# Performance work log

Hardware: AMD Instinct MI355X
Metric: run time of the kernel (lower is better)

The kernel has to match this reference:

```python
"""Hybrid bidirectional backbone for a flow-matching generator over latent tokens.

Inputs:
  x      (BATCH, SEQ, D_MODEL)      noisy latent tokens, raster order over a grid of width GRID_W
  c      (BATCH, D_MODEL)           per-sample conditioning vector (timestep + pooled condition)
  ctx    (BATCH, CTX_LEN, D_MODEL)  context tokens (un-noised prefix through the same trunk)
  c_ctx  (D_MODEL,)                 learned conditioning vector for context tokens
  plus per-layer parameters stacked on a leading DEPTH axis.
Output: (BATCH, SEQ, D_MODEL) latent stream after DEPTH layers.

Each layer: macaron half-step SwiGLU -> parallel mixer (bidirectional chunkwise mLSTM,
bidirectional RG-LRU, bidirectional chunked gated DeltaNet over the column-major grid order)
merged by per-channel sigmoid gates -> macaron half-step SwiGLU. Every sub-layer uses sandwich
RMSNorm and adaLN shift/scale/gate. Context tokens read only context; latent recurrent scans start
from the final context state of the same direction.
"""
import math
import jax
import jax.numpy as jnp
from jax import lax
import numpy as np

D_MODEL = 1024
BATCH = 4
SEQ = 4096
DEPTH = 4

GRID_W = 64
CTX_LEN = 256
EPS = 1e-6
N_BRANCH = 3
BRANCH_W = D_MODEL // 2
N_MOD = 9
D_FF = ((8 * D_MODEL // 3 + 255) // 256) * 256
CONV_W = 4
CONV_LEFT = 2
ML_HEADS = 4
ML_DV = BRANCH_W // ML_HEADS
ML_DK = ML_DV // 2
ML_QK = ML_HEADS * ML_DK
ML_V = BRANCH_W
ML_CHUNK = 64
LRU_WIDTH = BRANCH_W
LRU_BLOCKS = 8
LRU_BLOCK = LRU_WIDTH // LRU_BLOCKS
LRU_C = 8.0
DN_HEADS = 4
DN_DV = BRANCH_W // DN_HEADS
DN_DK = DN_DV
DN_K = DN_HEADS * DN_DK
DN_V = BRANCH_W
DN_CHUNK = 64
IN_WIDTHS = (ML_QK, ML_QK, ML_V, ML_V, 4 * ML_HEADS,
             LRU_WIDTH, LRU_WIDTH,
             DN_K, DN_K, DN_V, DN_V, 4 * DN_HEADS,
             N_BRANCH * D_MODEL)
D_IN = sum(IN_WIDTHS)


def rmsnorm(x, g):
    x32 = x.astype(jnp.float32)
    y = x32 * lax.rsqrt(jnp.mean(x32 * x32, axis=-1, keepdims=True) + EPS)
    return (y * g.astype(jnp.float32)).astype(x.dtype)


def l2norm(x):
    x32 = x.astype(jnp.float32)
    return (x32 * lax.rsqrt(jnp.sum(x32 * x32, axis=-1, keepdims=True) + EPS)).astype(x.dtype)


def modulate(x, g, shift, scale):
    return rmsnorm(x, g) * (1 + scale) + shift


def centred_conv(x, w):
    L = x.shape[1]
    xp = jnp.pad(x, ((0, 0), (CONV_LEFT, CONV_W - 1 - CONV_LEFT), (0, 0)))
    return sum(xp[:, j:j + L] * w[j] for j in range(CONV_W))


def to_chunks(a, T):
    B, L = a.shape[:2]
    return jnp.moveaxis(a.reshape((B, L // T, T) + a.shape[2:]), 1, 0)


def from_chunks(a):
    nc, B, T = a.shape[:3]
    return jnp.moveaxis(a, 0, 1).reshape((B, nc * T) + a.shape[3:])


def to_colmajor(a):
    B, S = a.shape[:2]
    rows = S // GRID_W
    a = a.reshape((B, rows, GRID_W) + a.shape[2:])
    return jnp.swapaxes(a, 1, 2).reshape((B, S) + a.shape[3:])


def from_colmajor(a):
    B, S = a.shape[:2]
    rows = S // GRID_W
    a = a.reshape((B, GRID_W, rows) + a.shape[2:])
    return jnp.swapaxes(a, 1, 2).reshape((B, S) + a.shape[3:])


def bidir_prefix(scan_fn, ctx_f, ctx_b, lat_f, lat_b, init):
    flip = lambda t: tuple(jnp.flip(a, axis=1) for a in t)
    st_f, yc_f = scan_fn(ctx_f, init)
    _, yl_f = scan_fn(lat_f, st_f)
    st_b, yc_b = scan_fn(flip(ctx_b), init)
    _, yl_b = scan_fn(flip(lat_b), st_b)
    return yc_f + jnp.flip(yc_b, axis=1), yl_f + jnp.flip(yl_b, axis=1)


def mlstm_scan(inp, state):
    dtype = inp[0].dtype
    q, k, v, ig, fg = (a.astype(jnp.float32) for a in inp)
    T = ML_CHUNK
    causal = jnp.tril(jnp.ones((T, T), dtype=bool))

    def step(carry, blk):
        C, n, m = carry
        qc, kc, vc, ic, fc = blk
        b = jnp.cumsum(jax.nn.log_sigmoid(fc), axis=1)
        logD = b[:, :, None, :] - b[:, None, :, :] + ic[:, None, :, :]
        logD = jnp.where(causal[None, :, :, None], logD, -jnp.inf)
        inter = b + m[:, None, :]
        m_t = jnp.maximum(inter, jnp.max(logD, axis=2))
        w_in = jnp.exp(inter - m_t)
        s = jnp.einsum('bthd,bshd->btsh', qc, kc) * jnp.exp(logD - m_t[:, :, None, :])
        num = jnp.einsum('btsh,bshv->bthv', s, vc) + w_in[..., None] * jnp.einsum('bthd,bhdv->bthv', qc, C)
        den = jnp.sum(s, axis=2) + w_in * jnp.einsum('bthd,bhd->bth', qc, n)
        h = num / jnp.maximum(jnp.abs(den), jnp.exp(-m_t))[..., None]
        bT = b[:, -1]
        log_ws = bT[:, None, :] - b + ic
        m_new = jnp.maximum(bT + m, jnp.max(log_ws, axis=1))
        ws = jnp.exp(log_ws - m_new[:, None, :])
        dec = jnp.exp(bT + m - m_new)
        C = dec[..., None, None] * C + jnp.einsum('bth,bthd,bthv->bhdv', ws, kc, vc)
        n = dec[..., None] * n + jnp.einsum('bth,bthd->bhd', ws, kc)
        return (C, n, m_new), h

    state, h = lax.scan(step, state, tuple(to_chunks(a, T) for a in (q, k, v, ig, fg)))
    return state, from_chunks(h).astype(dtype)


def _mlstm_prep(q, k, v, gt, gate_b):
    B, L, _ = q.shape
    q = q.reshape(B, L, ML_HEADS, ML_DK) * (ML_DK ** -0.5)
    k = k.reshape(B, L, ML_HEADS, ML_DK)
    v = v.reshape(B, L, ML_HEADS, ML_DV)
    gt = gt.reshape(B, L, 4, ML_HEADS) + gate_b
    return (q, k, v, gt[:, :, 0], gt[:, :, 2]), (q, k, v, gt[:, :, 1], gt[:, :, 3])


def _mlstm_out(h, o, norm_g):
    B, L = h.shape[:2]
    h = rmsnorm(h, norm_g.reshape(ML_HEADS, ML_DV)).reshape(B, L, ML_V)
    return h * jax.nn.sigmoid(o)


def mlstm_branch(pc, pl, gate_b, norm_g, with_ctx_out):
    fc, bc = _mlstm_prep(pc[0], pc[1], pc[2], pc[4], gate_b)
    fl, bl = _mlstm_prep(pl[0], pl[1], pl[2], pl[4], gate_b)
    B = pl[0].shape[0]
    init = (jnp.zeros((B, ML_HEADS, ML_DK, ML_DV), jnp.float32),
            jnp.zeros((B, ML_HEADS, ML_DK), jnp.float32),
            jnp.zeros((B, ML_HEADS), jnp.float32))
    hc, hl = bidir_prefix(mlstm_scan, fc, bc, fl, bl, init)
    yc = _mlstm_out(hc, pc[3], norm_g) if with_ctx_out else None
    return yc, _mlstm_out(hl, pl[3], norm_g)


def blockdiag(x, w):
    B, L, C = x.shape
    return jnp.einsum('blni,nij->blnj', x.reshape(B, L, LRU_BLOCKS, LRU_BLOCK), w).reshape(B, L, C)


def lru_scan(inp, h0):
    dtype = inp[1].dtype
    log_a, bx = (a.astype(jnp.float32) for a in inp)
    a = jnp.exp(log_a)
    bx = bx.at[:, 0].add(a[:, 0] * h0)
    comb = lambda l, r: (l[0] * r[0], r[0] * l[1] + r[1])
    _, h = lax.associative_scan(comb, (a, bx), axis=1)
    return h[:, -1], h.astype(dtype)


def _lru_prep(xb, conv_w, conv_b, w_a, b_a, w_x, b_x, lam):
    xc = centred_conv(xb, conv_w) + conv_b

    def direction(d):
        r = jax.nn.sigmoid(blockdiag(xc, w_a[d]) + b_a[d])
        i = jax.nn.sigmoid(blockdiag(xc, w_x[d]) + b_x[d])
        log_a = -LRU_C * jax.nn.softplus(-lam[d]) * r
        return (log_a, jnp.sqrt(-jnp.expm1(2 * log_a)) * (i * xc))

    return direction(0), direction(1)


def lru_branch(pc, pl, conv_w, conv_b, w_a, b_a, w_x, b_x, lam, with_ctx_out):
    fc, bc = _lru_prep(pc[0], conv_w, conv_b, w_a, b_a, w_x, b_x, lam)
    fl, bl = _lru_prep(pl[0], conv_w, conv_b, w_a, b_a, w_x, b_x, lam)
    init = jnp.zeros((pl[0].shape[0], LRU_WIDTH), jnp.float32)
    hc, hl = bidir_prefix(lru_scan, fc, bc, fl, bl, init)
    yc = hc * jax.nn.gelu(pc[1]) if with_ctx_out else None
    return yc, hl * jax.nn.gelu(pl[1])


def gdn_scan(inp, S0):
    dtype = inp[0].dtype
    q, k, v, g, beta = (a.astype(jnp.float32) for a in inp)
    T = DN_CHUNK
    incl = jnp.tril(jnp.ones((T, T), dtype=bool))
    strict = jnp.tril(jnp.ones((T, T), dtype=bool), -1)
    eye = jnp.eye(T, dtype=jnp.float32)

    def step(S, blk):
        qc, kc, vc, gc, bc = blk
        qc, kc, vc = (jnp.swapaxes(a, 1, 2) for a in (qc, kc, vc))
        gc, bc = jnp.swapaxes(gc, 1, 2), jnp.swapaxes(bc, 1, 2)
        G = jnp.cumsum(gc, axis=-1)
        diff = G[..., :, None] - G[..., None, :]
        gam = jnp.where(incl, jnp.exp(jnp.where(incl, diff, 0.0)), 0.0)
        A = jnp.where(strict, bc[..., :, None] * jnp.einsum('bhtd,bhsd->bhts', kc, kc) * gam, 0.0)
        rhs = jnp.concatenate([bc[..., None] * vc, bc[..., None] * kc * jnp.exp(G)[..., None]], axis=-1)
        sol = lax.linalg.triangular_solve(eye + A, rhs, left_side=True, lower=True, unit_diagonal=True)
        u, w = sol[..., :DN_DV], sol[..., DN_DV:]
        vnew = u - jnp.einsum('bhtk,bhkv->bhtv', w, S)
        o = (jnp.exp(G)[..., None] * jnp.einsum('bhtk,bhkv->bhtv', qc, S)
             + jnp.einsum('bhts,bhsv->bhtv', jnp.einsum('bhtk,bhsk->bhts', qc, kc) * gam, vnew))
        GT = G[..., -1]
        S = (jnp.exp(GT)[..., None, None] * S
             + jnp.einsum('bhs,bhsk,bhsv->bhkv', jnp.exp(GT[..., None] - G), kc, vnew))
        return S, jnp.swapaxes(o, 1, 2)

    S, o = lax.scan(step, S0, tuple(to_chunks(a, T) for a in (q, k, v, g, beta)))
    return S, from_chunks(o).astype(dtype)


def _gdn_prep(q, k, v, ba, conv_w, a_log, dt_bias):
    B, L, _ = q.shape
    qkv = jax.nn.silu(centred_conv(jnp.concatenate([q, k, v], axis=-1), conv_w))
    q, k, v = jnp.split(qkv, [DN_K, 2 * DN_K], axis=-1)
    q = l2norm(q.reshape(B, L, DN_HEADS, DN_DK)) * (DN_DK ** -0.5)
    k = l2norm(k.reshape(B, L, DN_HEADS, DN_DK))
    v = v.reshape(B, L, DN_HEADS, DN_DV)
    ba = ba.reshape(B, L, 4, DN_HEADS).astype(jnp.float32)
    beta = jax.nn.sigmoid(ba[:, :, 0:2])
    g = -jnp.exp(a_log.astype(jnp.float32)) * jax.nn.softplus(ba[:, :, 2:4] + dt_bias.astype(jnp.float32))
    return (q, k, v, g[:, :, 0], beta[:, :, 0]), (q, k, v, g[:, :, 1], beta[:, :, 1])


def _gdn_out(o, z, norm_g):
    B, L = o.shape[:2]
    z = z.reshape(B, L, DN_HEADS, DN_DV)
    return (rmsnorm(o, norm_g) * jax.nn.silu(z)).reshape(B, L, DN_V)


def dn_branch(pc, pl, conv_w, a_log, dt_bias, norm_g, with_ctx_out):
    fc, bc = _gdn_prep(pc[0], pc[1], pc[2], pc[4], conv_w, a_log, dt_bias)
    fl, bl = _gdn_prep(to_colmajor(pl[0]), to_colmajor(pl[1]), to_colmajor(pl[2]), to_colmajor(pl[4]),
                       conv_w, a_log, dt_bias)
    init = jnp.zeros((pl[0].shape[0], DN_HEADS, DN_DK, DN_DV), jnp.float32)
    oc, ol = bidir_prefix(gdn_scan, fc, bc, fl, bl, init)
    yc = _gdn_out(oc, pc[3], norm_g) if with_ctx_out else None
    return yc, _gdn_out(from_colmajor(ol), pl[3], norm_g)


def _split_in(p):
    idx = np.cumsum(IN_WIDTHS)[:-1].tolist()
    return jnp.split(p, idx, axis=-1)


def merge(ys, gate_cols, w_branch, w_out):
    B, L, _ = gate_cols.shape
    gates = jax.nn.sigmoid(gate_cols.reshape(B, L, N_BRANCH, D_MODEL))
    proj = jnp.einsum('blnc,ncd->blnd', jnp.stack(ys, axis=2), w_branch)
    return jnp.sum(gates * proj, axis=2) @ w_out


def mixer(hc, hl, w_in, ml_gate_b, ml_norm_g, lru_conv_w, lru_conv_b, lru_w_a, lru_b_a, lru_w_x, lru_b_x,
          lru_lambda, dn_conv_w, dn_a_log, dn_dt_bias, dn_norm_g, w_branch, w_out, with_ctx_out):
    sc = _split_in(hc @ w_in)
    sl = _split_in(hl @ w_in)
    ml_c, ml_l = mlstm_branch(sc[0:5], sl[0:5], ml_gate_b, ml_norm_g, with_ctx_out)
    lr_c, lr_l = lru_branch(sc[5:7], sl[5:7], lru_conv_w, lru_conv_b, lru_w_a, lru_b_a, lru_w_x, lru_b_x,
                            lru_lambda, with_ctx_out)
    dn_c, dn_l = dn_branch(sc[7:12], sl[7:12], dn_conv_w, dn_a_log, dn_dt_bias, dn_norm_g, with_ctx_out)
    yl = merge((ml_l, lr_l, dn_l), sl[12], w_branch, w_out)
    yc = merge((ml_c, lr_c, dn_c), sc[12], w_branch, w_out) if with_ctx_out else None
    return yc, yl


def ffn_sub(x, mod, j, g_pre, g_post, w_gu, w_down):
    h = modulate(x, g_pre, mod[:, 3 * j], mod[:, 3 * j + 1])
    gu = h @ w_gu
    y = (jax.nn.silu(gu[..., :D_FF]) * gu[..., D_FF:]) @ w_down
    return x + 0.5 * mod[:, 3 * j + 2] * rmsnorm(y, g_post)


def setup_inputs(seed: int = 0) -> dict:
    key = jax.random.key(seed)
    ks = jax.random.split(key, 32)
    f32 = jnp.float32
    nrm = lambda i, shape, s: jax.random.normal(ks[i], shape, f32) * s
    x = nrm(0, (BATCH, SEQ, D_MODEL), 1.0)
    c = nrm(1, (BATCH, D_MODEL), 1.0)
    ctx = nrm(2, (BATCH, CTX_LEN, D_MODEL), 1.0)
    c_ctx = nrm(3, (D_MODEL,), 1.0)
    w_mod = nrm(4, (DEPTH, D_MODEL, N_MOD * D_MODEL), D_MODEL ** -0.5)
    b_mod = nrm(5, (DEPTH, N_MOD * D_MODEL), 0.02)
    norm_g = 1.0 + nrm(6, (DEPTH, 6, D_MODEL), 0.02)
    ffn_w_gu = nrm(7, (DEPTH, 2, D_MODEL, 2 * D_FF), D_MODEL ** -0.5)
    ffn_w_down = nrm(8, (DEPTH, 2, D_FF, D_MODEL), D_FF ** -0.5)
    w_in = nrm(9, (DEPTH, D_MODEL, D_IN), D_MODEL ** -0.5)
    ig_b = -2.0 + nrm(10, (DEPTH, 2, ML_HEADS), 0.1)
    fg_b = jnp.linspace(3.0, 6.0, ML_HEADS, dtype=f32) + nrm(11, (DEPTH, 2, ML_HEADS), 0.1)
    ml_gate_b = jnp.concatenate([ig_b, fg_b], axis=1)
    ml_norm_g = 1.0 + nrm(12, (DEPTH, ML_V), 0.02)
    lru_conv_w = nrm(13, (DEPTH, CONV_W, LRU_WIDTH), CONV_W ** -0.5)
    lru_conv_b = nrm(14, (DEPTH, LRU_WIDTH), 0.02)
    lru_w_a = nrm(15, (DEPTH, 2, LRU_BLOCKS, LRU_BLOCK, LRU_BLOCK), LRU_BLOCK ** -0.5)
    lru_b_a = nrm(16, (DEPTH, 2, LRU_WIDTH), 0.02)
    lru_w_x = nrm(17, (DEPTH, 2, LRU_BLOCKS, LRU_BLOCK, LRU_BLOCK), LRU_BLOCK ** -0.5)
    lru_b_x = nrm(18, (DEPTH, 2, LRU_WIDTH), 0.02)
    u = jax.random.uniform(ks[19], (DEPTH, 2, LRU_WIDTH), f32, 0.9, 0.999)
    sig = u ** (1.0 / LRU_C)
    lru_lambda = jnp.log(sig) - jnp.log1p(-sig)
    dn_conv_w = nrm(20, (DEPTH, CONV_W, 2 * DN_K + DN_V), CONV_W ** -0.5)
    dn_a_log = jnp.log(jax.random.uniform(ks[21], (DEPTH, 2, DN_HEADS), f32, 1.0, 16.0))
    dt = jnp.exp(jax.random.uniform(ks[22], (DEPTH, 2, DN_HEADS), f32, math.log(1e-3), math.log(0.1)))
    dn_dt_bias = dt + jnp.log(-jnp.expm1(-dt))
    dn_norm_g = 1.0 + nrm(23, (DEPTH, DN_DV), 0.02)
    w_branch = nrm(24, (DEPTH, N_BRANCH, BRANCH_W, D_MODEL), BRANCH_W ** -0.5)
    w_out = nrm(25, (DEPTH, D_MODEL, D_MODEL), D_MODEL ** -0.5)
    return {"x": x, "c": c, "ctx": ctx, "c_ctx": c_ctx, "w_mod": w_mod, "b_mod": b_mod,
            "norm_g": norm_g, "ffn_w_gu": ffn_w_gu, "ffn_w_down": ffn_w_down, "w_in": w_in,
            "ml_gate_b": ml_gate_b, "ml_norm_g": ml_norm_g, "lru_conv_w": lru_conv_w,
            "lru_conv_b": lru_conv_b, "lru_w_a": lru_w_a, "lru_b_a": lru_b_a, "lru_w_x": lru_w_x,
            "lru_b_x": lru_b_x, "lru_lambda": lru_lambda, "dn_conv_w": dn_conv_w,
            "dn_a_log": dn_a_log, "dn_dt_bias": dn_dt_bias, "dn_norm_g": dn_norm_g,
            "w_branch": w_branch, "w_out": w_out}


def reference(x, c, ctx, c_ctx, w_mod, b_mod, norm_g, ffn_w_gu, ffn_w_down, w_in, ml_gate_b, ml_norm_g,
              lru_conv_w, lru_conv_b, lru_w_a, lru_b_a, lru_w_x, lru_b_x, lru_lambda, dn_conv_w,
              dn_a_log, dn_dt_bias, dn_norm_g, w_branch, w_out):
    B = x.shape[0]
    z = ctx
    for l in range(DEPTH):
        last = l == DEPTH - 1
        mod_l = (jax.nn.silu(c) @ w_mod[l] + b_mod[l]).reshape(B, N_MOD, 1, D_MODEL)
        mod_c = (jax.nn.silu(c_ctx) @ w_mod[l] + b_mod[l]).reshape(1, N_MOD, 1, D_MODEL)
        x = ffn_sub(x, mod_l, 0, norm_g[l, 0], norm_g[l, 1], ffn_w_gu[l, 0], ffn_w_down[l, 0])
        z = ffn_sub(z, mod_c, 0, norm_g[l, 0], norm_g[l, 1], ffn_w_gu[l, 0], ffn_w_down[l, 0])
        hl = modulate(x, norm_g[l, 2], mod_l[:, 3], mod_l[:, 4])
        hc = modulate(z, norm_g[l, 2], mod_c[:, 3], mod_c[:, 4])
        yc, yl = mixer(hc, hl, w_in[l], ml_gate_b[l], ml_norm_g[l], lru_conv_w[l], lru_conv_b[l],
                       lru_w_a[l], lru_b_a[l], lru_w_x[l], lru_b_x[l], lru_lambda[l], dn_conv_w[l],
                       dn_a_log[l], dn_dt_bias[l], dn_norm_g[l], w_branch[l], w_out[l], not last)
        x = x + mod_l[:, 5] * rmsnorm(yl, norm_g[l, 3])
        x = ffn_sub(x, mod_l, 2, norm_g[l, 4], norm_g[l, 5], ffn_w_gu[l, 1], ffn_w_down[l, 1])
        if not last:
            z = z + mod_c[:, 5] * rmsnorm(yc, norm_g[l, 3])
            z = ffn_sub(z, mod_c, 2, norm_g[l, 4], norm_g[l, 5], ffn_w_gu[l, 1], ffn_w_down[l, 1])
    return x
```

## Files before the change

### kernel.hip

```cpp
#include <hip/hip_runtime.h>
#include <hip/hip_cooperative_groups.h>
#include <cstdio>
namespace cg = cooperative_groups;

#define LAS __attribute__((address_space(3)))
#define DEVI __device__ __forceinline__
typedef unsigned short bf16_t;
typedef short bf16x8 __attribute__((ext_vector_type(8)));
typedef float f32x4 __attribute__((ext_vector_type(4)));
typedef float f32x2 __attribute__((ext_vector_type(2)));
typedef unsigned u32x4 __attribute__((ext_vector_type(4)));
typedef unsigned u32x2 __attribute__((ext_vector_type(2)));

constexpr int D = 1024, NBATCH = 4, SEQ = 4096, CTXL = 256, DEPTH = 4, DFF = 2816, DINP = 7936;
constexpr int MLAT = NBATCH * SEQ, MTOT = MLAT + NBATCH * CTXL;
constexpr int NCH = 68;
constexpr int C_MLQ = 0, C_MLK = 256, C_MLV = 512, C_MLO = 1024, C_MLG = 1536, C_LRX = 1552, C_LRY = 2064,
              C_DNQ = 2576, C_DNZ = 4112, C_DNBA = 4624, C_GATE = 4640, C_END = 7712;
constexpr float EPS = 1e-6f;

constexpr size_t SZ_WGU = (size_t)2 * DFF * D * 2, SZ_WDN = (size_t)D * DFF * 2;
constexpr size_t WS_MOD = 16384;
constexpr size_t WS_WGU = 1u << 20;
constexpr size_t WS_WDN = WS_WGU + 2 * SZ_WGU;
constexpr size_t WS_WIN = WS_WDN + 2 * SZ_WDN;
constexpr size_t WS_WBR = WS_WIN + (size_t)DINP * D * 2;
constexpr size_t WS_WOUT = WS_WBR + (size_t)3 * D * 512 * 2;
constexpr size_t WS_WLRU = WS_WOUT + (size_t)D * D * 2;
constexpr size_t WS_X = WS_WLRU + (size_t)32 * 64 * 64 * 2;
constexpr size_t WS_H = WS_X + (size_t)MTOT * D * 4;
constexpr size_t WS_Y = WS_H + (size_t)MTOT * D * 2;
constexpr size_t WS_P = WS_Y + (size_t)MTOT * D * 4;
constexpr size_t WS_GU = WS_P + (size_t)MTOT * DINP * 2;
constexpr size_t WS_GB = WS_GU + (size_t)2176 * 64 * 128 * 2;
constexpr size_t WS_GN = WS_GB + (size_t)2176 * 128 * 128 * 2;
constexpr size_t WS_SM = WS_GN + (size_t)2176 * 128 * 128 * 2;
constexpr size_t SM_GDEC = 0, SM_MN = 16384, SM_MSC = SM_MN + 2176 * 64 * 4, SM_MM = SM_MSC + 2176 * 8, SM_LAGG = SM_MM + 2176 * 4 + 1024;
constexpr size_t WS_YC = WS_SM + SM_LAGG + (size_t)2 * 4 * NCH * 512 * 2 * 4 + 4096;
constexpr size_t WS_END = WS_YC + (size_t)1024 * D * 4;
constexpr int LDS_BYTES = 155648;
constexpr int REP_GU = 1, REP_DN = 1, REP_DNC = 1, REP_GEMM = 1, REP_PREP = 1, REP_PREPSEQ = 1, REP_CVT = 1, REP_GDNP = 1, REP_MLP = 1, REP_LRU0 = 1;

struct Params { const float* in[25]; float* out; unsigned char* ws; };
struct PW { unsigned char* ws; };

#define CAS __attribute__((address_space(4)))
DEVI const float* pin(int i) { const CAS char* k = (const CAS char*)__builtin_amdgcn_kernarg_segment_ptr(); return *(const float* const volatile CAS*)(k + 8 * i); }
DEVI int opaque(int v) { asm volatile("" : "+v"(v)); return v; }
DEVI unsigned char* opq(unsigned char* p) { unsigned v = (unsigned)(size_t)(LAS unsigned char*)p; asm volatile("" : "+s"(v)); return (unsigned char*)(LAS unsigned char*)(size_t)v; }
DEVI LAS unsigned char* opql(LAS unsigned char* p) { unsigned v = (unsigned)(size_t)p; asm volatile("" : "+s"(v)); return (LAS unsigned char*)(size_t)v; }
DEVI unsigned char* opq64(unsigned char* p) { unsigned long long v = (unsigned long long)p; asm volatile("" : "+s"(v)); return (unsigned char*)v; }
#define MYTID opaque(wv * 64 + (int)__builtin_amdgcn_mbcnt_hi(~0u, __builtin_amdgcn_mbcnt_lo(~0u, 0u)))
DEVI float bf2f(bf16_t v) { return __uint_as_float(((unsigned)v) << 16); }
DEVI unsigned f2bf(float f) { unsigned u = __float_as_uint(f); return (u + 0x7fffu + ((u >> 16) & 1u)) >> 16; }
DEVI unsigned pk2(float lo, float hi) { return f2bf(lo) | (f2bf(hi) << 16); }
DEVI float sigm(float x) { return __builtin_amdgcn_rcpf(1.f + __expf(-x)); }
DEVI float silu(float x) { return x * sigm(x); }
DEVI float softplus(float x) { return x > 20.f ? x : log1pf(__expf(x)); }
DEVI float logsig(float x) { return fminf(x, 0.f) - log1pf(__expf(-fabsf(x))); }
DEVI float gelu_t(float x) { float u = 0.7978845608f * (x + 0.044715f * x * x * x); float e = __expf(2.f * u); return x * (1.f - __builtin_amdgcn_rcpf(e + 1.f)); }
DEVI float wsum(float v) { for (int o = 32; o > 0; o >>= 1) v += __shfl_xor(v, o, 64); return v; }
DEVI float wmax(float v) { for (int o = 32; o > 0; o >>= 1) v = fmaxf(v, __shfl_xor(v, o, 64)); return v; }
DEVI void unpack8(u32x4 r, float* f) {
    f[0] = __uint_as_float(r[0] << 16); f[1] = __uint_as_float(r[0] & 0xffff0000u); f[2] = __uint_as_float(r[1] << 16); f[3] = __uint_as_float(r[1] & 0xffff0000u);
    f[4] = __uint_as_float(r[2] << 16); f[5] = __uint_as_float(r[2] & 0xffff0000u); f[6] = __uint_as_float(r[3] << 16); f[7] = __uint_as_float(r[3] & 0xffff0000u);
}
DEVI u32x4 pack8(const float* f) { u32x4 r; r[0] = pk2(f[0], f[1]); r[1] = pk2(f[2], f[3]); r[2] = pk2(f[4], f[5]); r[3] = pk2(f[6], f[7]); return r; }
DEVI bf16x8 ldfrag(const bf16_t* base, int ld, int row0, int k0, int lane) { return *(const bf16x8*)(base + (row0 + (lane & 15)) * ld + k0 + (lane >> 4) * 8); }
#define MFMA16(a, b, c) __builtin_amdgcn_mfma_f32_16x16x32_bf16(a, b, c, 0, 0, 0)

namespace pg8 {
constexpr int BM = 256, BK = 64, HALF = 128, HTB = HALF * BK * 2, NXCD = 8, WGM = 8;
DEVI int lds_byte(int r, int c) { const int st = (r >> 4) * 2 + (c >> 5), rr = r & 15, cc = c & 31, ob = rr * 64 + cc * 2; return st * 1024 + (ob ^ (((ob >> 9) & 1) << 5)); }
DEVI void stage_rc(int b, int& R, int& C) { const int st = b / 1024, sb = b % 1024, swz = sb ^ (((sb >> 9) & 1) << 5); R = (st >> 1) * 16 + swz / 64; C = (st & 1) * 32 + (swz % 64) / 2; }
DEVI int perm32(int rho) { const int n = rho >> 4, i = rho & 15; return 8 * (i >> 2) + 4 * n + (i & 3); }
struct Unit { int pm, pn, z; };
struct Gemm { const bf16_t* A; const bf16_t* Bt; int nM, nN, K, lda, nz, zA0, zA1, zA2, zB; int ldb, zAstep; };
struct Order {
    int nM, nN, nwg, G, c, nz, pm0, spread;
    DEVI void init(int nM_, int nN_, int nz_, int G_, int c_, int pm0_ = 0, int spread_ = 0) { nM = nM_; nN = nN_; nwg = nM * nN; G = G_; c = c_; nz = nz_; pm0 = pm0_; spread = spread_; }
    DEVI bool next(int i, Unit& u) const {
        int ti = i, z = 0; long L;
        if (spread) { L = (long)i * G + c; if (L >= (long)nwg * nz) return false; z = (int)(L / nwg); L -= (long)z * nwg; }
        else { if (nz == 3) { ti = i / 3; z = i - ti * 3; } L = (long)ti * G + c; if (L >= nwg) return false; }
        int wgid = (int)L; { const int q = nwg / NXCD, r = nwg % NXCD, xcd = wgid % NXCD, off = wgid / NXCD; wgid = (xcd < r ? xcd * (q + 1) : r * (q + 1) + (xcd - r) * q) + off; }
        const int nig = WGM * nN, gid = wgid / nig, fm = gid * WGM, gsz = (nM - fm) < WGM ? (nM - fm) : WGM;
        u.pm = pm0 + fm + ((wgid % nig) % gsz); u.pn = (wgid % nig) / gsz; u.z = z; return true;
    }
};

template <class Epi>
DEVI void gemm_phase(LAS unsigned char* lds_in, const Gemm g, const Order& S, const Epi& E, int wv) {
    LAS unsigned char* lds = opql(lds_in);
    const int tid = MYTID, wid = __builtin_amdgcn_readfirstlane(tid >> 6), lane = tid & 63, wr = wid >> 2, wc = wid & 3, fr = lane & 15, fq = lane >> 4;
    const int K = g.K, nt = K / BK, lda = g.lda, ldb = g.ldb;
    unsigned voffA[2], voffB[2];
#pragma unroll
    for (int i = 0; i < 2; ++i) { int R, C; stage_rc(tid * 16 + i * 8192, R, C); const int Rb = Epi::PERM ? ((R & ~31) + perm32(R & 31)) : R;
        voffA[i] = (unsigned)(R * lda + C) * 2u; voffB[i] = (unsigned)(Rb * ldb + C) * 2u; }
    const size_t kstep = (size_t)(BK * 2);
    const size_t hstepA = (size_t)HALF * lda * 2, hstepB = (size_t)HALF * ldb * 2;
    const unsigned ldsw = (unsigned)wid * 1024u;
    const int aoff = lds_byte(wr * 64 + fr, fq * 8), boff = lds_byte(wc * 32 + fr, fq * 8);
#define PG8_SA(b, h) (((b) * 2 + (h)) * HTB)
#define PG8_SB(b, h) ((4 + (b) * 2 + (h)) * HTB)
#define PG8_STAGE(bufoff, gbase, voff) do { _Pragma("unroll") for (int _i = 0; _i < 2; ++_i) \
        __builtin_amdgcn_global_load_lds((const unsigned*)((const char*)(gbase) + (voff)[_i]), (LAS unsigned*)(lds + (bufoff) + ldsw + _i * 8192), 16, 0, 0); } while (0)
#define PG8_LDA(dst, b, h) do { _Pragma("unroll") for (int m = 0; m < 4; ++m) _Pragma("unroll") for (int k = 0; k < 2; ++k) dst[m][k] = *(const LAS bf16x8*)(lds + PG8_SA(b, h) + aoff + m * 2048 + k * 1024); } while (0)
#define PG8_LDB(dst, b, h) do { _Pragma("unroll") for (int n = 0; n < 2; ++n) _Pragma("unroll") for (int k = 0; k < 2; ++k) dst[n][k] = *(const LAS bf16x8*)(lds + PG8_SB(b, h) + boff + n * 2048 + k * 1024); } while (0)
#define PG8_MMA(ai, bj, At, Bt) do { __builtin_amdgcn_s_setprio(1); _Pragma("unroll") for (int m = 0; m < 4; ++m) _Pragma("unroll") for (int n = 0; n < 2; ++n) _Pragma("unroll") for (int k = 0; k < 2; ++k) \
        acc[ai][bj][m][n] = __builtin_amdgcn_mfma_f32_16x16x32_bf16(Bt[n][k], At[m][k], acc[ai][bj][m][n], 0, 0, 0); __builtin_amdgcn_s_setprio(0); } while (0)
#define PG8_WAIT_V(n) asm volatile("s_waitcnt vmcnt(" #n ")" ::: "memory")
#define PG8_WAIT_L(n) asm volatile("s_waitcnt lgkmcnt(" #n ")" ::: "memory")
#define PG8_BAR __builtin_amdgcn_s_barrier()
#define PG8_SCHED __builtin_amdgcn_sched_barrier(0)
#define PG8_PA(u) ((const char*)g.A + ((size_t)(g.nz == 3 ? ((u).z == 0 ? g.zA0 : ((u).z == 1 ? g.zA1 : g.zA2)) : (u).z * g.zAstep) + (size_t)(u).pm * BM * lda) * 2)
#define PG8_PB(u) ((const char*)g.Bt + ((size_t)(u).z * g.zB + (size_t)(u).pn * BM * ldb) * 2)
    Unit cur, nxt; int ui = 0;
    if (!S.next(0, cur)) return;
    f32x4 acc[2][2][4][2];
#pragma unroll
    for (int a = 0; a < 2; ++a)
#pragma unroll
        for (int b = 0; b < 2; ++b)
#pragma unroll
            for (int m = 0; m < 4; ++m)
#pragma unroll
                for (int n = 0; n < 2; ++n) acc[a][b][m][n] = (f32x4){0.f, 0.f, 0.f, 0.f};
    bf16x8 At[4][2], B0[2][2], B1[2][2];
    const char* cA = PG8_PA(cur); const char* cB = PG8_PB(cur);
    PG8_STAGE(PG8_SB(0, 0), cB, voffB); PG8_STAGE(PG8_SA(0, 0), cA, voffA); PG8_STAGE(PG8_SB(0, 1), cB + hstepB, voffB); PG8_STAGE(PG8_SA(0, 1), cA + hstepA, voffA);
    if (wr == 1) PG8_BAR;
    PG8_WAIT_V(4); PG8_BAR;
    PG8_STAGE(PG8_SB(1, 0), cB + kstep, voffB); PG8_STAGE(PG8_SA(1, 0), cA + kstep, voffA); PG8_STAGE(PG8_SB(1, 1), cB + hstepB + kstep, voffB);
    PG8_WAIT_V(6); PG8_BAR;
    for (;;) {
        const bool has_next = S.next(ui + 1, nxt);
        const char* nA = has_next ? PG8_PA(nxt) : cA; const char* nB = has_next ? PG8_PB(nxt) : cB;
        for (int t = 0; t < nt; t += 2) {
            const bool last = (t == nt - 2);
            const char* a1 = cA + (size_t)(t + 1) * kstep;
            const char* a2 = last ? nA : cA + (size_t)(t + 2) * kstep; const char* b2 = last ? nB : cB + (size_t)(t + 2) * kstep;
            const char* a3 = a2 + kstep; const char* b3 = b2 + kstep;
            PG8_LDB(B0, 0, 0); PG8_SCHED; PG8_LDA(At, 0, 0); PG8_STAGE(PG8_SA(1, 1), a1 + hstepA, voffA);
            PG8_WAIT_L(8); PG8_BAR; PG8_WAIT_L(0); PG8_MMA(0, 0, At, B0); PG8_BAR; PG8_SCHED;
            PG8_LDB(B1, 0, 1); PG8_STAGE(PG8_SB(0, 0), b2, voffB);
            PG8_BAR; PG8_WAIT_L(0); PG8_MMA(0, 1, At, B1); PG8_BAR;
            PG8_LDA(At, 0, 1); PG8_STAGE(PG8_SA(0, 0), a2, voffA);
            PG8_BAR; PG8_WAIT_L(0); PG8_MMA(1, 0, At, B0); PG8_BAR; PG8_SCHED;
            PG8_STAGE(PG8_SB(0, 1), b2 + hstepB, voffB);
            PG8_WAIT_V(6); PG8_BAR; PG8_MMA(1, 1, At, B1); PG8_BAR;
            PG8_LDB(B0, 1, 0); PG8_SCHED; PG8_LDA(At, 1, 0); PG8_STAGE(PG8_SA(0, 1), a2 + hstepA, voffA);
            PG8_WAIT_L(8); PG8_BAR; PG8_WAIT_L(0); PG8_MMA(0, 0, At, B0); PG8_BAR; PG8_SCHED;
            PG8_LDB(B1, 1, 1); PG8_STAGE(PG8_SB(1, 0), b3, voffB);
            PG8_BAR; PG8_WAIT_L(0); PG8_MMA(0, 1, At, B1); PG8_BAR;
            PG8_LDA(At, 1, 1); PG8_STAGE(PG8_SA(1, 0), a3, voffA);
            PG8_BAR; PG8_WAIT_L(0); PG8_MMA(1, 0, At, B0); PG8_BAR; PG8_SCHED;
            PG8_STAGE(PG8_SB(1, 1), b3 + hstepB, voffB);
            PG8_WAIT_V(6); PG8_BAR; PG8_MMA(1, 1, At, B1); PG8_BAR;
        }
        E(acc, cur, wr, wc, fr, fq);
        if (!has_next) break;
#pragma unroll
        for (int a = 0; a < 2; ++a)
#pragma unroll
            for (int b = 0; b < 2; ++b)
#pragma unroll
                for (int m = 0; m < 4; ++m)
#pragma unroll
                    for (int n = 0; n < 2; ++n) acc[a][b][m][n] = (f32x4){0.f, 0.f, 0.f, 0.f};
        cur = nxt; cA = nA; cB = nB; ++ui;
    }
    PG8_WAIT_V(0);
    if (wr == 0) PG8_BAR;
    PG8_BAR;
#undef PG8_SA
#undef PG8_SB
#undef PG8_STAGE
#undef PG8_LDA
#undef PG8_LDB
#undef PG8_MMA
#undef PG8_WAIT_V
#undef PG8_WAIT_L
#undef PG8_BAR
#undef PG8_SCHED
#undef PG8_PA
#undef PG8_PB
}

struct EpiF32 {
    static constexpr bool PERM = false;
    float* C; int ldc; int row_base; size_t zstride;
    DEVI void operator()(const f32x4 (&acc)[2][2][4][2], const Unit& u, int wr, int wc, int fr, int fq) const {
        const int row0 = u.pm * BM + wr * 64 + fr - row_base, col0 = u.pn * BM + wc * 32 + 4 * fq;
#pragma unroll
        for (int ai = 0; ai < 2; ++ai)
#pragma unroll
            for (int m = 0; m < 4; ++m) { float* rowp = C + (size_t)u.z * zstride + (size_t)(row0 + ai * HALF + m * 16) * ldc + col0;
#pragma unroll
                for (int bj = 0; bj < 2; ++bj)
#pragma unroll
                    for (int n = 0; n < 2; ++n) *(f32x4*)(rowp + bj * HALF + n * 16) = acc[ai][bj][m][n]; }
    }
};
struct EpiAtomic {
    static constexpr bool PERM = false;
    float* C; int ldc; int row_base;
    DEVI void operator()(const f32x4 (&acc)[2][2][4][2], const Unit& u, int wr, int wc, int fr, int fq) const {
        const int row0 = u.pm * BM + wr * 64 + fr - row_base, col0 = u.pn * BM + wc * 32 + 4 * fq;
#pragma unroll
        for (int ai = 0; ai < 2; ++ai)
#pragma unroll
            for (int m = 0; m < 4; ++m) { float* rowp = C + (size_t)(row0 + ai * HALF + m * 16) * ldc + col0;
#pragma unroll
                for (int bj = 0; bj < 2; ++bj)
#pragma unroll
                    for (int n = 0; n < 2; ++n)
#pragma unroll
                        for (int e = 0; e < 4; ++e) __hip_atomic_fetch_add(rowp + bj * HALF + n * 16 + e, acc[ai][bj][m][n][e], __ATOMIC_RELAXED, __HIP_MEMORY_SCOPE_AGENT); }
    }
};
struct EpiSwiGLU {
    static constexpr bool PERM = false;
    bf16_t* O; int ldc;
    DEVI void operator()(const f32x4 (&acc)[2][2][4][2], const Unit& u, int wr, int wc, int fr, int fq) const {
        const int row0 = u.pm * BM + wr * 64 + fr, col0 = u.pn * 128 + wc * 32 + 8 * fq;
#pragma unroll
        for (int ai = 0; ai < 2; ++ai)
#pragma unroll
            for (int m = 0; m < 4; ++m) {
                float v[8];
#pragma unroll
                for (int bj = 0; bj < 2; ++bj)
#pragma unroll
                    for (int i = 0; i < 4; ++i) { const float gt = acc[ai][bj][m][0][i], up = acc[ai][bj][m][1][i]; v[bj * 4 + i] = silu(gt) * up; }
                *(u32x4*)(O + (size_t)(row0 + ai * HALF + m * 16) * ldc + col0) = pack8(v);
            }
    }
};
struct EpiInProj {
    static constexpr bool PERM = true;
    bf16_t* O; int ldc;
    DEVI void operator()(const f32x4 (&acc)[2][2][4][2], const Unit& u, int wr, int wc, int fr, int fq) const {
        const int row0 = u.pm * BM + wr * 64 + fr;
#pragma unroll
        for (int bj = 0; bj < 2; ++bj) {
            const int c0 = u.pn * BM + bj * HALF + wc * 32 + 8 * fq;
            int kind = 0;
            if (c0 >= C_MLO && c0 < C_MLG) kind = 1; else if (c0 >= C_LRY && c0 < C_DNQ) kind = 2; else if (c0 >= C_DNZ && c0 < C_DNBA) kind = 3; else if (c0 >= C_GATE) kind = 1;
#define INPROJ_STORE(FN) _Pragma("unroll") for (int ai = 0; ai < 2; ++ai) _Pragma("unroll") for (int m = 0; m < 4; ++m) { float v[8]; \
                _Pragma("unroll") for (int n = 0; n < 2; ++n) _Pragma("unroll") for (int i = 0; i < 4; ++i) { const float x = acc[ai][bj][m][n][i]; v[n * 4 + i] = FN; } \
                *(u32x4*)(O + (size_t)(row0 + ai * HALF + m * 16) * ldc + c0) = pack8(v); }
            if (kind == 0) { INPROJ_STORE(x) } else if (kind == 1) { INPROJ_STORE(sigm(x)) } else if (kind == 2) { INPROJ_STORE(gelu_t(x)) } else { INPROJ_STORE(silu(x)) }
#undef INPROJ_STORE
        }
    }
};
struct EpiBranch {
    static constexpr bool PERM = false;
    const bf16_t* P; float* T; bf16_t* U;
    DEVI void operator()(const f32x4 (&acc)[2][2][4][2], const Unit& u, int wr, int wc, int fr, int fq) const {
        const int row0 = u.pm * BM + wr * 64 + fr, col0 = u.pn * BM + wc * 32 + 4 * fq; const int z = u.z;
#pragma unroll
        for (int ai = 0; ai < 2; ++ai)
#pragma unroll
            for (int m = 0; m < 4; ++m) { const size_t row = (size_t)(row0 + ai * HALF + m * 16);
#pragma unroll
                for (int bj = 0; bj < 2; ++bj)
#pragma unroll
                    for (int n = 0; n < 2; ++n) { const int col = col0 + bj * HALF + n * 16;
                        const u32x2 gr = *(const u32x2*)(P + row * DINP + C_GATE + z * D + col);
                        f32x4 a = acc[ai][bj][m][n];
                        a[0] *= __uint_as_float(gr[0] << 16); a[1] *= __uint_as_float(gr[0] & 0xffff0000u); a[2] *= __uint_as_float(gr[1] << 16); a[3] *= __uint_as_float(gr[1] & 0xffff0000u);
                        float* tp = T + row * D + col;
                        if (z == 0) *(f32x4*)tp = a;
                        else if (z == 1) { f32x4 o = *(f32x4*)tp; *(f32x4*)tp = o + a; }
                        else { f32x4 o = *(f32x4*)tp; o = o + a; u32x2 w; w[0] = pk2(o[0], o[1]); w[1] = pk2(o[2], o[3]); *(u32x2*)(U + row * D + col) = w; }
                    } }
    }
};
}

DEVI int tok_row(bool gdn, int dir, int b, int c, int t) {
    if (c < 4) { int p = c * 64 + t; if (dir) p = 255 - p; return MLAT + b * 256 + p; }
    int p = (c - 4) * 64 + t; if (dir) p = 4095 - p;
    const int s = gdn ? ((p & 63) * 64 + (p >> 6)) : p;
    return b * 4096 + s;
}
DEVI int pos_row(bool gdn, int b, bool isctx, int p) {
    if (isctx) { if (p < 0 || p >= 256) return -1; return MLAT + b * 256 + p; }
    if (p < 0 || p >= 4096) return -1;
    const int s = gdn ? ((p & 63) * 64 + (p >> 6)) : p;
    return b * 4096 + s;
}
DEVI int dir_chunk(int dir, int j) { return dir ? (j < 4 ? 3 - j : 71 - j) : j; }

DEVI int gu_rowmap(int s) {
    const int n = s >= DFF ? 1 : 0, a = s - n * DFF, pn = a >> 7, r = a & 127, wc = r >> 5, fq = (r >> 3) & 3, bj = (r >> 2) & 1, i = r & 3;
    return 256 * pn + 128 * bj + 32 * wc + 16 * n + 4 * fq + i;
}
DEVI void cvt_tile(const float* src, int ldsrc, int Nvalid, int k0, int n0, bf16_t* dst, int lddst, int mode, float* buf, int lane) {
#pragma unroll 4
    for (int it = 0; it < 16; ++it) {
        const int row = it * 4 + (lane >> 4), c4 = (lane & 15) * 4;
        f32x4 v = (f32x4){0.f, 0.f, 0.f, 0.f};
        if (n0 + c4 < Nvalid) v = *(const f32x4*)(src + (size_t)(k0 + row) * ldsrc + n0 + c4);
        float* bp = buf + row * 65 + c4; bp[0] = v[0]; bp[1] = v[1]; bp[2] = v[2]; bp[3] = v[3];
    }
    asm volatile("s_waitcnt lgkmcnt(0)" ::: "memory"); __builtin_amdgcn_wave_barrier();
#pragma unroll 2
    for (int it = 0; it < 8; ++it) {
        const int nc = it * 8 + (lane >> 3), kk = (lane & 7) * 8;
        float f[8];
#pragma unroll
        for (int e = 0; e < 8; ++e) f[e] = buf[(kk + e) * 65 + nc];
        const int drow = mode == 1 ? gu_rowmap(n0 + nc) : (n0 + nc);
        *(u32x4*)(dst + (size_t)drow * lddst + k0 + kk) = pack8(f);
    }
    asm volatile("s_waitcnt lgkmcnt(0)" ::: "memory"); __builtin_amdgcn_wave_barrier();
}
DEVI void convert_phase(const PW& pw0, int l, unsigned char* shm_in, int gwave, int nwaves, int wid, int lane) {
    const PW p{opq64(pw0.ws)};
    unsigned char* shm = opq(shm_in);
    float* buf = (float*)shm + wid * (64 * 65);
    unsigned char* ws = p.ws;
    for (int t = gwave; t < 6880; t += nwaves) {
        int r = t;
        if (r < 2816) { const int f = r / 1408; r -= f * 1408; const int kt = r / 88, ntl = r % 88;
            cvt_tile(pin(7) + ((size_t)(l * 2 + f)) * D * 2 * DFF, 2 * DFF, 2 * DFF, kt * 64, ntl * 64, (bf16_t*)(ws + WS_WGU + f * SZ_WGU), D, 1, buf, lane); continue; }
        r -= 2816;
        if (r < 1408) { const int f = r / 704; r -= f * 704; const int kt = r / 16, ntl = r % 16;
            cvt_tile(pin(8) + ((size_t)(l * 2 + f)) * DFF * D, D, D, kt * 64, ntl * 64, (bf16_t*)(ws + WS_WDN + f * SZ_WDN), DFF, 0, buf, lane); continue; }
        r -= 1408;
        if (r < 1984) { const int kt = r / 124, ntl = r % 124;
            cvt_tile(pin(9) + (size_t)l * D * C_END, C_END, C_END, kt * 64, ntl * 64, (bf16_t*)(ws + WS_WIN), D, 0, buf, lane); continue; }
        r -= 1984;
        if (r < 384) { const int n = r / 128; r -= n * 128; const int kt = r / 16, ntl = r % 16;
            cvt_tile(pin(23) + ((size_t)(l * 3 + n)) * 512 * D, D, D, kt * 64, ntl * 64, (bf16_t*)(ws + WS_WBR) + (size_t)n * D * 512, 512, 0, buf, lane); continue; }
        r -= 384;
        if (r < 256) { const int kt = r / 16, ntl = r % 16;
            cvt_tile(pin(24) + (size_t)l * D * D, D, D, kt * 64, ntl * 64, (bf16_t*)(ws + WS_WOUT), D, 0, buf, lane); continue; }
        r -= 256;
        { const int gate = r >> 4, dn = r & 15;
            cvt_tile(pin(gate ? 16 : 14) + ((size_t)l * 16 + dn) * 4096, 64, 64, 0, 0, (bf16_t*)(ws + WS_WLRU) + (size_t)(gate * 16 + dn) * 4096, 64, 0, buf, lane); }
    }
}

DEVI void mod_phase(const PW& pw0, unsigned char* shm_in, int wv) {
    const PW p{opq64(pw0.ws)};
    unsigned char* shm = opq(shm_in);
    float* sC = (float*)shm;
    float* red = sC + 5 * 1024;
    const int tid = MYTID;
    __syncthreads();
    for (int i = tid; i < 5 * 1024; i += 512) { const int v = i >> 10, k = i & 1023; const float x = v < 4 ? pin(1)[v * 1024 + k] : pin(3)[k]; sC[i] = silu(x); }
    __syncthreads();
    float* MOD = (float*)(p.ws + WS_MOD);
    const int cgp = tid & 15, is = tid >> 4;
    for (int task = blockIdx.x; task < DEPTH * 144; task += gridDim.x) {
        const int l = task / 144, col0 = (task % 144) * 64;
        float acc[5][4];
#pragma unroll
        for (int v = 0; v < 5; ++v)
#pragma unroll
            for (int e = 0; e < 4; ++e) acc[v][e] = 0.f;
        const float* wp = pin(4) + ((size_t)l * 1024 + is * 32) * 9216 + col0 + cgp * 4;
#pragma unroll 8
        for (int r = 0; r < 32; ++r) {
            const f32x4 w = *(const f32x4*)(wp + (size_t)r * 9216);
#pragma unroll
            for (int v = 0; v < 5; ++v) { const float s = sC[v * 1024 + is * 32 + r];
#pragma unroll
                for (int e = 0; e < 4; ++e) acc[v][e] += s * w[e]; }
        }
#pragma unroll
        for (int v = 0; v < 5; ++v)
#pragma unroll
            for (int e = 0; e < 4; ++e) red[tid * 20 + v * 4 + e] = acc[v][e];
        __syncthreads();
        if (tid < 320) { const int v = tid >> 6, c = tid & 63; float s = 0.f;
            for (int k = 0; k < 32; ++k) s += red[(k * 16 + (c >> 2)) * 20 + v * 4 + (c & 3)];
            MOD[((size_t)(l * 5 + v)) * 9216 + col0 + c] = s + pin(5)[(size_t)l * 9216 + col0 + c]; }
        __syncthreads();
    }
}

DEVI void rowwise_phase(const PW& pw0, int mode, int nrows, int l, int kgate, float coef, int gpost_i, int ln, int gpre_i, int kshift, int nzc, int gwave, int nwaves, int lane) {
    const PW p{opq64(pw0.ws)};
    float* X = (float*)(p.ws + WS_X); const float* Y0 = (const float*)(p.ws + WS_Y); const float* YC = (const float*)(p.ws + WS_GB); bf16_t* H = (bf16_t*)(p.ws + WS_H);
    const float* MOD = (const float*)(p.ws + WS_MOD);
    for (int row = gwave; row < nrows; row += nwaves) {
        const int v = row < MLAT ? (row >> 12) : 4;
        f32x4 x[4];
        if (mode == 0) {
            const float* src = row < MLAT ? pin(0) + (size_t)row * D : pin(2) + (size_t)(row - MLAT) * D;
#pragma unroll
            for (int i = 0; i < 4; ++i) x[i] = *(const f32x4*)(src + lane * 4 + 256 * i);
        } else {
            f32x4 y[4]; float ss = 0.f;
            const float* Y = row < MLAT ? Y0 + (size_t)row * D : YC + (size_t)(row - MLAT) * D;
            if (row >= MLAT) {
#pragma unroll
                for (int ih = 0; ih < 2; ++ih) {
                    f32x4 t[11][2];
#pragma unroll
                    for (int z = 0; z < 11; ++z)
#pragma unroll
                        for (int i2 = 0; i2 < 2; ++i2) t[z][i2] = z < nzc ? *(const f32x4*)(Y + (size_t)z * 1024 * D + lane * 4 + 256 * (ih * 2 + i2)) : (f32x4){0.f, 0.f, 0.f, 0.f};
#pragma unroll
                    for (int i2 = 0; i2 < 2; ++i2) { f32x4 a = t[0][i2];
#pragma unroll
                        for (int z = 1; z < 11; ++z) a = a + t[z][i2];
                        y[ih * 2 + i2] = a; }
                }
            }
#pragma unroll
            for (int i = 0; i < 4; ++i) { if (row < MLAT) y[i] = *(const f32x4*)(Y + lane * 4 + 256 * i); x[i] = *(const f32x4*)(X + (size_t)row * D + lane * 4 + 256 * i); }
#pragma unroll
            for (int i = 0; i < 4; ++i) ss += y[i][0] * y[i][0] + y[i][1] * y[i][1] + y[i][2] * y[i][2] + y[i][3] * y[i][3];
            ss = wsum(ss); const float rs = rsqrtf(ss * (1.f / D) + EPS) * coef;
            const float* gp = pin(6) + ((size_t)l * 6 + gpost_i) * D; const float* gt = MOD + ((size_t)(l * 5 + v) * 9 + kgate) * D;
#pragma unroll
            for (int i = 0; i < 4; ++i) { const f32x4 g = *(const f32x4*)(gp + lane * 4 + 256 * i), m = *(const f32x4*)(gt + lane * 4 + 256 * i);
                x[i] = x[i] + m * (y[i] * rs * g); }
        }
        if (mode == 2) {
#pragma unroll
            for (int i = 0; i < 4; ++i) *(f32x4*)((float*)pin(25) + (size_t)row * D + lane * 4 + 256 * i) = x[i];
            continue;
        }
#pragma unroll
        for (int i = 0; i < 4; ++i) *(f32x4*)(X + (size_t)row * D + lane * 4 + 256 * i) = x[i];
        float ss = 0.f;
#pragma unroll
        for (int i = 0; i < 4; ++i) ss += x[i][0] * x[i][0] + x[i][1] * x[i][1] + x[i][2] * x[i][2] + x[i][3] * x[i][3];
        ss = wsum(ss); const float rs = rsqrtf(ss * (1.f / D) + EPS);
        const float* gp = pin(6) + ((size_t)ln * 6 + gpre_i) * D; const float* sh = MOD + ((size_t)(ln * 5 + v) * 9 + kshift) * D; const float* sc = sh + D;
#pragma unroll
        for (int i = 0; i < 4; ++i) { const f32x4 g = *(const f32x4*)(gp + lane * 4 + 256 * i), a = *(const f32x4*)(sh + lane * 4 + 256 * i), s = *(const f32x4*)(sc + lane * 4 + 256 * i);
            const f32x4 h = x[i] * rs * g * (s + 1.f) + a; u32x2 w; w[0] = pk2(h[0], h[1]); w[1] = pk2(h[2], h[3]);
            *(u32x2*)(H + (size_t)row * D + lane * 4 + 256 * i) = w; }
    }
}

DEVI void gdn_load(const bf16_t* P, const float* convw, int b, int c, int h, int dir, int want, bf16_t* sQ, bf16_t* sK, bf16_t* sKT, bf16_t* sVT, int tid) {
    const bool isctx = c < 4;
#pragma unroll
    for (int r = 0; r < 6; ++r) {
        const int task = tid + 512 * r, seg = r >> 1, rem = task & 1023, t = rem >> 4, cgp = rem & 15;
        if (seg == 0 && !(want & 1)) continue;
        if (seg == 1 && !(want & 6)) continue;
        if (seg == 2 && !(want & 8)) continue;
        int p = (isctx ? c : c - 4) * 64 + t; if (dir) p = (isctx ? 255 : 4095) - p;
        const int ch = seg * 512 + h * 128 + cgp * 8;
        float a[8];
#pragma unroll
        for (int e = 0; e < 8; ++e) a[e] = 0.f;
#pragma unroll
        for (int j = 0; j < 4; ++j) {
            const int row = pos_row(true, b, isctx, p + j - 2);
            if (row >= 0) {
                const u32x4 raw = *(const u32x4*)(P + (size_t)row * DINP + C_DNQ + ch); float x[8]; unpack8(raw, x);
                const f32x4 w0 = *(const f32x4*)(convw + j * 1536 + ch), w1 = *(const f32x4*)(convw + j * 1536 + ch + 4);
                a[0] += w0[0] * x[0]; a[1] += w0[1] * x[1]; a[2] += w0[2] * x[2]; a[3] += w0[3] * x[3];
                a[4] += w1[0] * x[4]; a[5] += w1[1] * x[5]; a[6] += w1[2] * x[6]; a[7] += w1[3] * x[7];
            }
        }
        float ss = 0.f;
#pragma unroll
        for (int e = 0; e < 8; ++e) { a[e] = silu(a[e]); ss += a[e] * a[e]; }
        if (seg < 2) {
            ss += __shfl_xor(ss, 1, 64); ss += __shfl_xor(ss, 2, 64); ss += __shfl_xor(ss, 4, 64); ss += __shfl_xor(ss, 8, 64);
            float inv = rsqrtf(ss + EPS); if (seg == 0) inv *= 0.08838834764831845f;
#pragma unroll
            for (int e = 0; e < 8; ++e) a[e] *= inv;
        }
        if (seg == 0) *(u32x4*)(sQ + t * 136 + cgp * 8) = pack8(a);
        else if (seg == 1) {
            if (want & 2) *(u32x4*)(sK + t * 136 + cgp * 8) = pack8(a);
            if (want & 4) {
#pragma unroll
                for (int e = 0; e < 8; ++e) sKT[(cgp * 8 + e) * 72 + t] = (bf16_t)f2bf(a[e]); }
        } else {
#pragma unroll
            for (int e = 0; e < 8; ++e) sVT[(cgp * 8 + e) * 72 + t] = (bf16_t)f2bf(a[e]);
        }
    }
}
DEVI void gdn_gates(const PW& p, const bf16_t* P, int l, int b, int c, int h, int dir, float* sc, int lane) {
    const int row = tok_row(true, dir, b, c, lane);
    const float bb = bf2f(P[(size_t)row * DINP + C_DNBA + dir * 4 + h]), aa = bf2f(P[(size_t)row * DINP + C_DNBA + 8 + dir * 4 + h]);
    const float beta = sigm(bb);
    const float g = -__expf(pin(20)[l * 8 + dir * 4 + h]) * softplus(aa + pin(21)[l * 8 + dir * 4 + h]);
    float G = g;
#pragma unroll
    for (int o = 1; o < 64; o <<= 1) { const float t = __shfl_up(G, o, 64); if (lane >= o) G += t; }
    const float GT = __shfl(G, 63, 64);
    sc[lane] = G; sc[64 + lane] = beta; sc[128 + lane] = __expf(G); sc[192 + lane] = __expf(GT - G); if (lane == 0) sc[256] = __expf(GT);
}

DEVI void gdn_prep_item(const PW& pw0, int l, int item, unsigned char* shm_in, int wv) {
    const PW p{opq64(pw0.ws)};
    unsigned char* shm = opq(shm_in);
    const int tid = MYTID, wid = __builtin_amdgcn_readfirstlane(tid >> 6), lane = tid & 63, fr = lane & 15, fq = lane >> 4;
    const int c = item % NCH, h = (item / NCH) & 3, b = (item / (NCH * 4)) & 3, dir = item / (NCH * 16);
    const bf16_t* P = (const bf16_t*)(p.ws + WS_P);
    bf16_t* sK = (bf16_t*)shm;
    bf16_t* sKT = (bf16_t*)(shm + 17408);
    bf16_t* sVT = (bf16_t*)(shm + 35840);
    float* sTm = (float*)(shm + 54272);
    bf16_t* sT1 = (bf16_t*)(shm + 71680);
    bf16_t* sT2 = (bf16_t*)(shm + 80896);
    bf16_t* sWT = (bf16_t*)(shm + 90112);
    bf16_t* sUT = (bf16_t*)(shm + 108544);
    float* sc = (float*)(shm + 126976);
    if (wid == 0) gdn_gates(p, P, l, b, c, h, dir, sc, lane);
    gdn_load(P, pin(19) + (size_t)l * 4 * 1536, b, c, h, dir, 2 | 4 | 8, nullptr, sK, sKT, sVT, tid);
    __syncthreads();
#pragma unroll
    for (int ti = 0; ti < 2; ++ti) {
        const int tile = wid * 2 + ti, mt = tile >> 2, nt = tile & 3;
        f32x4 acc = (f32x4){0.f, 0.f, 0.f, 0.f};
#pragma unroll
        for (int kk = 0; kk < 4; ++kk) acc = MFMA16(ldfrag(sK, 136, mt * 16, kk * 32, lane), ldfrag(sK, 136, nt * 16, kk * 32, lane), acc);
        const int s = nt * 16 + fr;
#pragma unroll
        for (int j = 0; j < 4; ++j) { const int t = mt * 16 + fq * 4 + j; sTm[t * 68 + s] = s < t ? sc[64 + t] * acc[j] * __expf(sc[t] - sc[s]) : 0.f; }
    }
    __syncthreads();
    float* tmpY = (float*)sWT;
    if (wid < 4) {
        const int o = wid * 16, c = lane & 15;
        int lz; asm volatile("v_mov_b32 %0, 0" : "=v"(lz));
        const float* tm = sTm + lz;
        float x[16];
#pragma unroll
        for (int t = 0; t < 16; ++t) {
            float v = -sTm[(o + t) * 68 + o + c];
#pragma unroll
            for (int s4 = 0; s4 < (t + 3) / 4; ++s4) {
                const f32x4 a = *(const f32x4*)(tm + (o + t) * 68 + o + s4 * 4);
#pragma unroll
                for (int e = 0; e < 4; ++e) if (s4 * 4 + e < t) v -= a[e] * x[s4 * 4 + e];
            }
            x[t] = v;
        }
        asm volatile("s_waitcnt lgkmcnt(0)" ::: "memory");
        if (lane < 16) {
#pragma unroll
            for (int t = 0; t < 16; ++t) sTm[(o + t) * 68 + o + c] = x[t] + (t == c ? 1.f : 0.f);
        }
    }
    __syncthreads();
    {
        const int blk = tid >> 8, r = (tid >> 4) & 15, c = tid & 15, ib = (blk ? 3 : 1) * 16, jb = ib - 16;
        float y = 0.f;
#pragma unroll
        for (int s2 = 0; s2 < 16; ++s2) y += sTm[(ib + r) * 68 + jb + s2] * sTm[(jb + s2) * 68 + jb + c];
        tmpY[blk * 272 + r * 17 + c] = y;
        __syncthreads();
        float z = 0.f;
#pragma unroll
        for (int s2 = 0; s2 < 16; ++s2) z += sTm[(ib + r) * 68 + ib + s2] * tmpY[blk * 272 + s2 * 17 + c];
        __syncthreads();
        sTm[(ib + r) * 68 + jb + c] = -z;
    }
    __syncthreads();
    {
        float y[2];
#pragma unroll
        for (int u = 0; u < 2; ++u) { const int o = tid + 512 * u, r = o >> 5, c = o & 31; float a = 0.f;
#pragma unroll 8
            for (int s2 = 0; s2 < 32; ++s2) a += sTm[(32 + r) * 68 + s2] * sTm[s2 * 68 + c];
            y[u] = a; }
#pragma unroll
        for (int u = 0; u < 2; ++u) { const int o = tid + 512 * u, r = o >> 5, c = o & 31; tmpY[r * 33 + c] = y[u]; }
        __syncthreads();
#pragma unroll
        for (int u = 0; u < 2; ++u) { const int o = tid + 512 * u, r = o >> 5, c = o & 31; float a = 0.f;
#pragma unroll 8
            for (int s2 = 0; s2 < 32; ++s2) a += sTm[(32 + r) * 68 + 32 + s2] * tmpY[s2 * 33 + c];
            y[u] = a; }
#pragma unroll
        for (int u = 0; u < 2; ++u) { const int o = tid + 512 * u, r = o >> 5, c = o & 31; sTm[(32 + r) * 68 + c] = -y[u]; }
    }
    __syncthreads();
#pragma unroll
    for (int u = 0; u < 8; ++u) {
        const int o = tid + 512 * u, t = o >> 6, s2 = o & 63; const float xv = sTm[t * 68 + s2], bt = sc[64 + s2];
        sT1[t * 72 + s2] = (bf16_t)f2bf(xv * bt * sc[128 + s2]); sT2[t * 72 + s2] = (bf16_t)f2bf(xv * bt);
    }
    __syncthreads();
    bf16_t* GW = (bf16_t*)(p.ws + WS_H) + (size_t)item * 64 * 128;
    bf16_t* GU = (bf16_t*)(p.ws + WS_GU) + (size_t)item * 64 * 128;
    {
        const int tid2 = opaque(tid), lane = tid2 & 63, fr = lane & 15, fq = lane >> 4;
        const int mt = wid;
#pragma unroll
        for (int nt = 0; nt < 4; ++nt) {
            f32x4 aw = (f32x4){0.f, 0.f, 0.f, 0.f}, au = aw;
#pragma unroll
            for (int kk = 0; kk < 2; ++kk) { aw = MFMA16(ldfrag(sKT, 72, mt * 16, kk * 32, lane), ldfrag(sT1, 72, nt * 16, kk * 32, lane), aw);
                au = MFMA16(ldfrag(sVT, 72, mt * 16, kk * 32, lane), ldfrag(sT2, 72, nt * 16, kk * 32, lane), au); }
            const int t = nt * 16 + fr, r0 = mt * 16 + fq * 4; const float dec = sc[192 + t];
            u32x2 w; w[0] = pk2(aw[0], aw[1]); w[1] = pk2(aw[2], aw[3]); *(u32x2*)(GW + t * 128 + r0) = w;
            w[0] = pk2(au[0], au[1]); w[1] = pk2(au[2], au[3]); *(u32x2*)(GU + t * 128 + r0) = w;
#pragma unroll
            for (int j = 0; j < 4; ++j) { sWT[(r0 + j) * 72 + t] = (bf16_t)f2bf(aw[j] * dec); sUT[(r0 + j) * 72 + t] = (bf16_t)f2bf(au[j] * dec); }
        }
    }
    __syncthreads();
    bf16_t* GB = (bf16_t*)(p.ws + WS_GB) + (size_t)item * 128 * 128;
    bf16_t* GN = (bf16_t*)(p.ws + WS_GN) + (size_t)item * 128 * 128;
    {
        const int tid2 = opaque(tid), lane = tid2 & 63, fr = lane & 15, fq = lane >> 4;
        const int mt = wid;
#pragma unroll
        for (int nt = 0; nt < 8; ++nt) {
            f32x4 ab = (f32x4){0.f, 0.f, 0.f, 0.f}, an = ab;
#pragma unroll
            for (int kk = 0; kk < 2; ++kk) { ab = MFMA16(ldfrag(sWT, 72, mt * 16, kk * 32, lane), ldfrag(sKT, 72, nt * 16, kk * 32, lane), ab);
                an = MFMA16(ldfrag(sKT, 72, mt * 16, kk * 32, lane), ldfrag(sUT, 72, nt * 16, kk * 32, lane), an); }
            const int cc = nt * 16 + fr, r0 = mt * 16 + fq * 4;
            u32x2 w; w[0] = pk2(-ab[0], -ab[1]); w[1] = pk2(-ab[2], -ab[3]); *(u32x2*)(GB + cc * 128 + r0) = w;
            w[0] = pk2(an[0], an[1]); w[1] = pk2(an[2], an[3]); *(u32x2*)(GN + cc * 128 + r0) = w;
        }
    }
    if (tid == 0) ((float*)(p.ws + WS_SM + SM_GDEC))[item] = sc[256];
    __syncthreads();
}

DEVI void gdn_seq_unit(const PW& pw0, int unit, unsigned char* shm_in, int wv) {
    const PW p{opq64(pw0.ws)};
    unsigned char* shm = opq(shm_in);
    const int tid = MYTID, wid = __builtin_amdgcn_readfirstlane(tid >> 6), lane = tid & 63, fr = lane & 15, fq = lane >> 4;
    const int chain = unit >> 3, es = unit & 7;
    bf16_t* sS = (bf16_t*)shm;
    const bf16_t* GB = (const bf16_t*)(p.ws + WS_GB) + (size_t)chain * NCH * 16384;
    bf16_t* GN = (bf16_t*)(p.ws + WS_GN) + (size_t)chain * NCH * 16384;
    const float* GDEC = (const float*)(p.ws + WS_SM + SM_GDEC) + chain * NCH;
    f32x4 acc = (f32x4){0.f, 0.f, 0.f, 0.f};
    constexpr int PF = 4;
    bf16x8 an[PF][4]; u32x2 nn[PF]; float dn[PF];
    const size_t aoff = (size_t)(wid * 16 + fr) * 128 + fq * 8, noff = (size_t)(es * 16 + fr) * 128 + wid * 16 + fq * 4;
#pragma unroll
    for (int u = 0; u < PF; ++u) {
#pragma unroll
        for (int kk = 0; kk < 4; ++kk) an[u][kk] = *(const bf16x8*)(GB + (size_t)u * 16384 + aoff + kk * 32);
        nn[u] = *(const u32x2*)(GN + (size_t)u * 16384 + noff); dn[u] = GDEC[u];
    }
#pragma unroll 1
    for (int c0 = 0; c0 < NCH; c0 += PF) {
#pragma unroll
        for (int u = 0; u < PF; ++u) {
            const int c = c0 + u;
            bf16x8 a[4]; const u32x2 ncur = nn[u]; const float dcur = dn[u];
#pragma unroll
            for (int kk = 0; kk < 4; ++kk) a[kk] = an[u][kk];
            u32x2 sw; sw[0] = pk2(acc[0], acc[1]); sw[1] = pk2(acc[2], acc[3]);
            bf16_t* sb = sS + (c & 1) * (16 * 136);
            *(u32x2*)(sb + fr * 136 + wid * 16 + fq * 4) = sw;
            *(u32x2*)(GN + (size_t)c * 16384 + noff) = sw;
            if (c + PF < NCH) {
#pragma unroll
                for (int kk = 0; kk < 4; ++kk) an[u][kk] = *(const bf16x8*)(GB + (size_t)(c + PF) * 16384 + aoff + kk * 32);
                nn[u] = *(const u32x2*)(GN + (size_t)(c + PF) * 16384 + noff); dn[u] = GDEC[c + PF];
            }
            __syncthreads();
            acc[0] = dcur * acc[0] + __uint_as_float(ncur[0] << 16); acc[1] = dcur * acc[1] + __uint_as_float(ncur[0] & 0xffff0000u);
            acc[2] = dcur * acc[2] + __uint_as_float(ncur[1] << 16); acc[3] = dcur * acc[3] + __uint_as_float(ncur[1] & 0xffff0000u);
#pragma unroll
            for (int kk = 0; kk < 4; ++kk) acc = MFMA16(a[kk], ldfrag(sb, 136, 0, kk * 32, lane), acc);
        }
    }
    __syncthreads();
}

DEVI void gdn_out_item(const PW& pw0, int l, int item, unsigned char* shm_in, int wv) {
    const PW p{opq64(pw0.ws)};
    unsigned char* shm = opq(shm_in);
    const int tid = MYTID, wid = __builtin_amdgcn_readfirstlane(tid >> 6), lane = tid & 63, fr = lane & 15, fq = lane >> 4;
    const int j = item % NCH, h = (item / NCH) & 3, b = item / (NCH * 4);
    bf16_t* P = (bf16_t*)(p.ws + WS_P);
    bf16_t* sQ = (bf16_t*)shm;
    bf16_t* sK = (bf16_t*)(shm + 17408);
    bf16_t* sST = (bf16_t*)(shm + 34816);
    bf16_t* sW = (bf16_t*)(shm + 69632);
    bf16_t* sVN = (bf16_t*)(shm + 87040);
    bf16_t* sA2 = (bf16_t*)(shm + 105472);
    float* sO = (float*)(shm + 114688);
    float* sc = (float*)(shm + 148480);
#pragma unroll 1
    for (int dir = 0; dir < 2; ++dir) {
        const int c = dir_chunk(dir, j);
        const int it2 = ((dir * 4 + b) * 4 + h) * NCH + c;
        if (wid == 0) gdn_gates(p, P, l, b, c, h, dir, sc, lane);
        gdn_load(P, pin(19) + (size_t)l * 4 * 1536, b, c, h, dir, 1 | 2, sQ, sK, nullptr, nullptr, tid);
        const bf16_t* GS = (const bf16_t*)(p.ws + WS_GN) + (size_t)it2 * 16384;
        const bf16_t* GW = (const bf16_t*)(p.ws + WS_H) + (size_t)it2 * 8192;
        const bf16_t* GU = (const bf16_t*)(p.ws + WS_GU) + (size_t)it2 * 8192;
#pragma unroll
        for (int r = 0; r < 4; ++r) { const int idx = tid + 512 * r, row = idx >> 4, cg8 = (idx & 15) * 8; *(u32x4*)(sST + row * 136 + cg8) = *(const u32x4*)(GS + row * 128 + cg8); }
#pragma unroll
        for (int r = 0; r < 2; ++r) { const int idx = tid + 512 * r, row = idx >> 4, cg8 = (idx & 15) * 8; *(u32x4*)(sW + row * 136 + cg8) = *(const u32x4*)(GW + row * 128 + cg8); }
        __syncthreads();
        {
            const int mt = wid;
#pragma unroll
            for (int nt = 0; nt < 4; ++nt) {
                f32x4 a = (f32x4){0.f, 0.f, 0.f, 0.f};
#pragma unroll
                for (int kk = 0; kk < 4; ++kk) a = MFMA16(ldfrag(sST, 136, mt * 16, kk * 32, lane), ldfrag(sW, 136, nt * 16, kk * 32, lane), a);
                const int t = nt * 16 + fr, e0 = mt * 16 + fq * 4;
                const u32x2 ur = *(const u32x2*)(GU + t * 128 + e0);
                sVN[(e0 + 0) * 72 + t] = (bf16_t)f2bf(__uint_as_float(ur[0] << 16) - a[0]); sVN[(e0 + 1) * 72 + t] = (bf16_t)f2bf(__uint_as_float(ur[0] & 0xffff0000u) - a[1]);
                sVN[(e0 + 2) * 72 + t] = (bf16_t)f2bf(__uint_as_float(ur[1] << 16) - a[2]); sVN[(e0 + 3) * 72 + t] = (bf16_t)f2bf(__uint_as_float(ur[1] & 0xffff0000u) - a[3]);
            }
#pragma unroll
            for (int ti = 0; ti < 2; ++ti) {
                const int tile = wid * 2 + ti, m2 = tile >> 2, n2 = tile & 3;
                f32x4 a = (f32x4){0.f, 0.f, 0.f, 0.f};
#pragma unroll
                for (int kk = 0; kk < 4; ++kk) a = MFMA16(ldfrag(sQ, 136, m2 * 16, kk * 32, lane), ldfrag(sK, 136, n2 * 16, kk * 32, lane), a);
                const int s = n2 * 16 + fr;
#pragma unroll
                for (int jj = 0; jj < 4; ++jj) { const int t = m2 * 16 + fq * 4 + jj; sA2[t * 72 + s] = (bf16_t)f2bf(s <= t ? a[jj] * __expf(sc[t] - sc[s]) : 0.f); }
            }
        }
        __syncthreads();
        {
            const int nt = wid;
#pragma unroll
            for (int mt = 0; mt < 4; ++mt) {
                f32x4 a = (f32x4){0.f, 0.f, 0.f, 0.f};
#pragma unroll
                for (int kk = 0; kk < 4; ++kk) a = MFMA16(ldfrag(sQ, 136, mt * 16, kk * 32, lane), ldfrag(sST, 136, nt * 16, kk * 32, lane), a);
#pragma unroll
                for (int jj = 0; jj < 4; ++jj) a[jj] *= sc[128 + mt * 16 + fq * 4 + jj];
#pragma unroll
                for (int kk = 0; kk < 2; ++kk) a = MFMA16(ldfrag(sA2, 72, mt * 16, kk * 32, lane), ldfrag(sVN, 72, nt * 16, kk * 32, lane), a);
                const int e = nt * 16 + fr;
#pragma unroll
                for (int jj = 0; jj < 4; ++jj) { const int t = mt * 16 + fq * 4 + jj; const int i = dir ? 63 - t : t; if (dir) sO[i * 132 + e] += a[jj]; else sO[i * 132 + e] = a[jj]; }
            }
        }
        __syncthreads();
    }
    {
        const int i = tid >> 3, e0 = (tid & 7) * 16;
        float v[16], ss = 0.f;
#pragma unroll
        for (int e = 0; e < 16; ++e) { v[e] = sO[i * 132 + e0 + e]; ss += v[e] * v[e]; }
        ss += __shfl_xor(ss, 1, 64); ss += __shfl_xor(ss, 2, 64); ss += __shfl_xor(ss, 4, 64);
        const float rs = rsqrtf(ss * (1.f / 128.f) + EPS);
        const int row = tok_row(true, 0, b, j, i);
        bf16_t* zp = P + (size_t)row * DINP + C_DNZ + h * 128 + e0;
        const float* g = pin(22) + l * 128 + e0;
#pragma unroll
        for (int half = 0; half < 2; ++half) {
            float z[8]; unpack8(*(const u32x4*)(zp + half * 8), z); float o[8];
#pragma unroll
            for (int e = 0; e < 8; ++e) o[e] = v[half * 8 + e] * rs * g[half * 8 + e] * z[e];
            *(u32x4*)(zp + half * 8) = pack8(o);
        }
    }
    __syncthreads();
}

DEVI float ml_gates(const PW& p, const bf16_t* P, int l, int b, int c, int h, int dir, float* sc, int lane) {
    const int row = tok_row(false, dir, b, c, lane);
    const float ig = bf2f(P[(size_t)row * DINP + C_MLG + dir * 4 + h]) + pin(10)[l * 16 + dir * 4 + h];
    const float fg = bf2f(P[(size_t)row * DINP + C_MLG + (2 + dir) * 4 + h]) + pin(10)[l * 16 + (2 + dir) * 4 + h];
    float bb = logsig(fg);
#pragma unroll
    for (int o = 1; o < 64; o <<= 1) { const float t = __shfl_up(bb, o, 64); if (lane >= o) bb += t; }
    sc[lane] = bb; sc[64 + lane] = ig;
    return __shfl(bb, 63, 64);
}
DEVI void ml_prep_item(const PW& pw0, int l, int item, unsigned char* shm_in, int wv) {
    const PW p{opq64(pw0.ws)};
    unsigned char* shm = opq(shm_in);
    const int tid = MYTID, wid = __builtin_amdgcn_readfirstlane(tid >> 6), lane = tid & 63, fr = lane & 15, fq = lane >> 4;
    const int c = item % NCH, h = (item / NCH) & 3, b = (item / (NCH * 4)) & 3, dir = item / (NCH * 16);
    const bf16_t* P = (const bf16_t*)(p.ws + WS_P);
    bf16_t* sKT = (bf16_t*)shm;
    bf16_t* sVT = (bf16_t*)(shm + 9216);
    float* sc = (float*)(shm + 27648);
    if (wid == 0) {
        const float bT = ml_gates(p, P, l, b, c, h, dir, sc, lane);
        const float lw = bT - sc[lane] + sc[64 + lane];
        const float Mc = wmax(lw);
        sc[128 + lane] = __expf(lw - Mc);
        if (lane == 0) { float* msc = (float*)(p.ws + WS_SM + SM_MSC) + item * 2; msc[0] = bT; msc[1] = Mc; }
    }
    __syncthreads();
    {
        const int t = tid >> 3, cg8 = (tid & 7) * 8; const int row = tok_row(false, dir, b, c, t);
        float x[8]; unpack8(*(const u32x4*)(P + (size_t)row * DINP + C_MLK + h * 64 + cg8), x);
#pragma unroll
        for (int e = 0; e < 8; ++e) sKT[(cg8 + e) * 72 + t] = (bf16_t)f2bf(x[e]);
    }
#pragma unroll
    for (int r = 0; r < 2; ++r) {
        const int idx = tid + 512 * r, t = idx >> 4, cg8 = (idx & 15) * 8; const int row = tok_row(false, dir, b, c, t);
        float x[8]; unpack8(*(const u32x4*)(P + (size_t)row * DINP + C_MLV + h * 128 + cg8), x); const float w = sc[128 + t];
#pragma unroll
        for (int e = 0; e < 8; ++e) sVT[(cg8 + e) * 72 + t] = (bf16_t)f2bf(x[e] * w);
    }
    __syncthreads();
    float* KV = (float*)(p.ws + WS_Y) + (size_t)item * 8192;
    {
        const int nt = wid;
#pragma unroll
        for (int mt = 0; mt < 4; ++mt) {
            f32x4 a = (f32x4){0.f, 0.f, 0.f, 0.f};
#pragma unroll
            for (int kk = 0; kk < 2; ++kk) a = MFMA16(ldfrag(sKT, 72, mt * 16, kk * 32, lane), ldfrag(sVT, 72, nt * 16, kk * 32, lane), a);
            *(f32x4*)(KV + (nt * 16 + fr) * 64 + mt * 16 + fq * 4) = a;
        }
    }
    if (tid < 64) { float s = 0.f;
        for (int t = 0; t < 64; ++t) s += sc[128 + t] * bf2f(sKT[tid * 72 + t]);
        ((float*)(p.ws + WS_SM + SM_MN))[item * 64 + tid] = s; }
    __syncthreads();
}
DEVI void ml_seq(const PW& pw0, int gtid, int nthreads) {
    const PW p{opq64(pw0.ws)};
    const float* MSC = (const float*)(p.ws + WS_SM + SM_MSC);
    float* MM = (float*)(p.ws + WS_SM + SM_MM);
    for (int g = gtid; g < 32 * 4096 + 32 * 32; g += nthreads) {
        const bool isn = g >= 32 * 4096; const int gg = isn ? g - 32 * 4096 : g;
        const int chain = isn ? gg >> 5 : gg >> 12, e2 = isn ? gg & 31 : gg & 4095;
        float* base = isn ? (float*)(p.ws + WS_SM + SM_MN) + (size_t)chain * NCH * 64 + e2 * 2 : (float*)(p.ws + WS_Y) + (size_t)chain * NCH * 8192 + e2 * 2;
        const int stride = isn ? 64 : 8192;
        float m = 0.f; f32x2 C = (f32x2){0.f, 0.f};
        for (int c0 = 0; c0 < NCH; c0 += 17) {
            f32x2 kv[17]; f32x2 sc[17];
#pragma unroll
            for (int u = 0; u < 17; ++u) { kv[u] = *(const f32x2*)(base + (size_t)(c0 + u) * stride); sc[u] = *(const f32x2*)(MSC + (chain * NCH + c0 + u) * 2); }
#pragma unroll
            for (int u = 0; u < 17; ++u) {
                *(f32x2*)(base + (size_t)(c0 + u) * stride) = C;
                if (!isn && e2 == 0) MM[chain * NCH + c0 + u] = m;
                const float mn = fmaxf(sc[u][0] + m, sc[u][1]);
                const float a = __expf(sc[u][0] + m - mn), s = __expf(sc[u][1] - mn);
                C = C * a + kv[u] * s; m = mn;
            }
        }
    }
}
DEVI void ml_out_item(const PW& pw0, int l, int item, unsigned char* shm_in, int wv) {
    const PW p{opq64(pw0.ws)};
    unsigned char* shm = opq(shm_in);
    const int tid = MYTID, wid = __builtin_amdgcn_readfirstlane(tid >> 6), lane = tid & 63, fr = lane & 15, fq = lane >> 4;
    const int j = item % NCH, h = (item / NCH) & 3, b = item / (NCH * 4);
    bf16_t* P = (bf16_t*)(p.ws + WS_P);
    bf16_t* sQ = (bf16_t*)shm;
    bf16_t* sK = (bf16_t*)(shm + 9216);
    bf16_t* sVT = (bf16_t*)(shm + 18432);
    bf16_t* sCT = (bf16_t*)(shm + 36864);
    bf16_t* sS = (bf16_t*)(shm + 55296);
    float* sO = (float*)(shm + 64512);
    float* sc = (float*)(shm + 98304);
#pragma unroll 1
    for (int dir = 0; dir < 2; ++dir) {
        const int c = dir_chunk(dir, j);
        const int it2 = ((dir * 4 + b) * 4 + h) * NCH + c;
        if (wid == 0) {
            ml_gates(p, P, l, b, c, h, dir, sc, lane);
            const float m = ((const float*)(p.ws + WS_SM + SM_MM))[it2];
            const float bb = sc[lane];
            float pm = sc[64 + lane] - bb;
#pragma unroll
            for (int o = 1; o < 64; o <<= 1) { const float t = __shfl_up(pm, o, 64); if (lane >= o) pm = fmaxf(pm, t); }
            const float mt = bb + fmaxf(m, pm);
            sc[128 + lane] = mt; sc[192 + lane] = __expf(bb + m - mt);
            sc[320 + lane] = ((const float*)(p.ws + WS_SM + SM_MN))[it2 * 64 + lane];
        }
        {
            const int t = tid >> 3, cg8 = (tid & 7) * 8; const int row = tok_row(false, dir, b, c, t);
            float x[8]; unpack8(*(const u32x4*)(P + (size_t)row * DINP + C_MLQ + h * 64 + cg8), x);
#pragma unroll
            for (int e = 0; e < 8; ++e) x[e] *= 0.125f;
            *(u32x4*)(sQ + t * 72 + cg8) = pack8(x);
            *(u32x4*)(sK + t * 72 + cg8) = *(const u32x4*)(P + (size_t)row * DINP + C_MLK + h * 64 + cg8);
        }
#pragma unroll
        for (int r = 0; r < 2; ++r) {
            const int idx = tid + 512 * r, t = idx >> 4, cg8 = (idx & 15) * 8; const int row = tok_row(false, dir, b, c, t);
            float x[8]; unpack8(*(const u32x4*)(P + (size_t)row * DINP + C_MLV + h * 128 + cg8), x);
#pragma unroll
            for (int e = 0; e < 8; ++e) sVT[(cg8 + e) * 72 + t] = (bf16_t)f2bf(x[e]);
        }
        {
            const float* CT = (const float*)(p.ws + WS_Y) + (size_t)it2 * 8192;
#pragma unroll
            for (int r = 0; r < 4; ++r) { const int idx = tid + 512 * r, e = idx >> 4, d4 = (idx & 15) * 4; const f32x4 v = *(const f32x4*)(CT + e * 64 + d4);
                u32x2 w; w[0] = pk2(v[0], v[1]); w[1] = pk2(v[2], v[3]); *(u32x2*)(sCT + e * 72 + d4) = w; }
        }
        __syncthreads();
#pragma unroll
        for (int ti = 0; ti < 2; ++ti) {
            const int tile = wid * 2 + ti, m2 = tile >> 2, n2 = tile & 3;
            f32x4 a = (f32x4){0.f, 0.f, 0.f, 0.f};
#pragma unroll
            for (int kk = 0; kk < 2; ++kk) a = MFMA16(ldfrag(sQ, 72, m2 * 16, kk * 32, lane), ldfrag(sK, 72, n2 * 16, kk * 32, lane), a);
            const int s = n2 * 16 + fr;
#pragma unroll
            for (int jj = 0; jj < 4; ++jj) { const int t = m2 * 16 + fq * 4 + jj;
                sS[t * 72 + s] = (bf16_t)f2bf(s <= t ? a[jj] * __expf(sc[t] - sc[s] + sc[64 + s] - sc[128 + t]) : 0.f); }
        }
        __syncthreads();
        if (tid < 64) {
            float ds = 0.f, qn = 0.f;
            for (int s = 0; s < 64; ++s) { ds += bf2f(sS[tid * 72 + s]); qn += bf2f(sQ[tid * 72 + s]) * sc[320 + s]; }
            const float den = ds + sc[192 + tid] * qn;
            sc[256 + tid] = 1.f / fmaxf(fabsf(den), __expf(-sc[128 + tid]));
        }
        __syncthreads();
        {
            const int nt = wid;
#pragma unroll
            for (int mt = 0; mt < 4; ++mt) {
                f32x4 a = (f32x4){0.f, 0.f, 0.f, 0.f};
#pragma unroll
                for (int kk = 0; kk < 2; ++kk) a = MFMA16(ldfrag(sQ, 72, mt * 16, kk * 32, lane), ldfrag(sCT, 72, nt * 16, kk * 32, lane), a);
#pragma unroll
                for (int jj = 0; jj < 4; ++jj) a[jj] *= sc[192 + mt * 16 + fq * 4 + jj];
#pragma unroll
                for (int kk = 0; kk < 2; ++kk) a = MFMA16(ldfrag(sS, 72, mt * 16, kk * 32, lane), ldfrag(sVT, 72, nt * 16, kk * 32, lane), a);
                const int e = nt * 16 + fr;
#pragma unroll
                for (int jj = 0; jj < 4; ++jj) { const int t = mt * 16 + fq * 4 + jj; const int i = dir ? 63 - t : t; const float hv = a[jj] * sc[256 + t];
                    if (dir) sO[i * 132 + e] += hv; else sO[i * 132 + e] = hv; }
            }
        }
        __syncthreads();
    }
    {
        const int i = tid >> 3, e0 = (tid & 7) * 16;
        float v[16], ss = 0.f;
#pragma unroll
        for (int e = 0; e < 16; ++e) { v[e] = sO[i * 132 + e0 + e]; ss += v[e] * v[e]; }
        ss += __shfl_xor(ss, 1, 64); ss += __shfl_xor(ss, 2, 64); ss += __shfl_xor(ss, 4, 64);
        const float rs = rsqrtf(ss * (1.f / 128.f) + EPS);
        const int row = tok_row(false, 0, b, j, i);
        bf16_t* op = P + (size_t)row * DINP + C_MLO + h * 128 + e0;
        const float* g = pin(11) + l * 512 + h * 128 + e0;
#pragma unroll
        for (int half = 0; half < 2; ++half) {
            float z[8]; unpack8(*(const u32x4*)(op + half * 8), z); float o[8];
#pragma unroll
            for (int e = 0; e < 8; ++e) o[e] = v[half * 8 + e] * rs * g[half * 8 + e] * z[e];
            *(u32x4*)(op + half * 8) = pack8(o);
        }
    }
    __syncthreads();
}

DEVI void lru_item(const PW& pw0, int l, int item, int mode, unsigned char* shm_in, int wv) {
    const PW p{opq64(pw0.ws)};
    unsigned char* shm = opq(shm_in);
    const int tid = MYTID, wid = __builtin_amdgcn_readfirstlane(tid >> 6), lane = tid & 63, fr = lane & 15, fq = lane >> 4;
    const int j = item % NCH, b = item / NCH; const bool isctx = j < 4;
    bf16_t* P = (bf16_t*)(p.ws + WS_P);
    bf16_t* sX = (bf16_t*)shm;
    const int p0 = (isctx ? j : j - 4) * 64;
    const float* cw = pin(12) + (size_t)l * 4 * 512; const float* cb = pin(13) + (size_t)l * 512;
    {
        const int ch = lane * 8, i0 = wid * 8;
        f32x4 w[4][2];
#pragma unroll
        for (int jj = 0; jj < 4; ++jj) { w[jj][0] = *(const f32x4*)(cw + jj * 512 + ch); w[jj][1] = *(const f32x4*)(cw + jj * 512 + ch + 4); }
        const f32x4 b0 = *(const f32x4*)(cb + ch), b1 = *(const f32x4*)(cb + ch + 4);
        u32x4 raw[11];
#pragma unroll
        for (int r = 0; r < 11; ++r) { const int row = pos_row(false, b, isctx, p0 + i0 + r - 2);
            raw[r] = (u32x4){0u, 0u, 0u, 0u}; if (row >= 0) raw[r] = *(const u32x4*)(P + (size_t)row * DINP + C_LRX + ch); }
#pragma unroll
        for (int i = 0; i < 8; ++i) {
            float a[8] = {b0[0], b0[1], b0[2], b0[3], b1[0], b1[1], b1[2], b1[3]};
#pragma unroll
            for (int jj = 0; jj < 4; ++jj) { float x[8]; unpack8(raw[i + jj], x);
#pragma unroll
                for (int e = 0; e < 4; ++e) { a[e] += w[jj][0][e] * x[e]; a[4 + e] += w[jj][1][e] * x[4 + e]; } }
            *(u32x4*)(sX + (i0 + i) * 520 + ch) = pack8(a);
        }
    }
    __syncthreads();
    const int blk = wid;
    const bf16_t* WL = (const bf16_t*)(p.ws + WS_WLRU);
    float* LAGG = (float*)(p.ws + WS_SM + SM_LAGG);
#pragma unroll 1
    for (int n4 = 0; n4 < 4; ++n4) {
        const int ch = blk * 64 + n4 * 16 + fr;
        float hsum[4][4];
#pragma unroll
        for (int mt = 0; mt < 4; ++mt)
#pragma unroll
            for (int jj = 0; jj < 4; ++jj) hsum[mt][jj] = 0.f;
#pragma unroll
        for (int dir = 0; dir < 2; ++dir) {
            const bf16_t* wa = WL + (size_t)(0 * 16 + dir * 8 + blk) * 4096 + (n4 * 16 + fr) * 64 + fq * 8;
            const bf16_t* wx = WL + (size_t)(1 * 16 + dir * 8 + blk) * 4096 + (n4 * 16 + fr) * 64 + fq * 8;
            bf16x8 ba[2], bx[2];
#pragma unroll
            for (int kk = 0; kk < 2; ++kk) { ba[kk] = *(const bf16x8*)(wa + kk * 32); bx[kk] = *(const bf16x8*)(wx + kk * 32); }
            const float bias_a = pin(15)[(size_t)l * 1024 + dir * 512 + ch], bias_x = pin(17)[(size_t)l * 1024 + dir * 512 + ch];
            const float cl = -8.f * softplus(-pin(18)[(size_t)l * 1024 + dir * 512 + ch]);
            float av[4][4], bv[4][4];
#pragma unroll
            for (int mt = 0; mt < 4; ++mt) {
                f32x4 aa = (f32x4){0.f, 0.f, 0.f, 0.f}, ax = aa;
#pragma unroll
                for (int kk = 0; kk < 2; ++kk) { const bf16x8 af = ldfrag(sX, 520, mt * 16, blk * 64 + kk * 32, lane); aa = MFMA16(af, ba[kk], aa); ax = MFMA16(af, bx[kk], ax); }
#pragma unroll
                for (int jj = 0; jj < 4; ++jj) {
                    const int t = mt * 16 + fq * 4 + jj;
                    const float rr = sigm(aa[jj] + bias_a), ii = sigm(ax[jj] + bias_x), la = cl * rr;
                    const float ea = __expf(la);
                    av[mt][jj] = ea;
                    bv[mt][jj] = __builtin_amdgcn_sqrtf(fmaxf(1.f - ea * ea, 0.f)) * ii * bf2f(sX[t * 520 + ch]);
                }
            }
            const int c = dir_chunk(dir, j);
            const size_t aidx = (((size_t)dir * 4 + b) * NCH + c) * 512 + ch;
            float hin = mode ? LAGG[aidx * 2] : 0.f;
            float Pc = 1.f, Hc = 0.f;
#pragma unroll
            for (int mi = 0; mi < 4; ++mi) {
                const int mt = dir ? 3 - mi : mi;
                float Pl = 1.f, Hl = 0.f;
#pragma unroll
                for (int ji = 0; ji < 4; ++ji) { const int jj = dir ? 3 - ji : ji; Pl = av[mt][jj] * Pl; Hl = av[mt][jj] * Hl + bv[mt][jj]; }
                float Pq[4], Hq[4];
#pragma unroll
                for (int q = 0; q < 4; ++q) { Pq[q] = __shfl(Pl, fr + 16 * q, 64); Hq[q] = __shfl(Hl, fr + 16 * q, 64); }
                if (mode == 0) {
#pragma unroll
                    for (int qi = 0; qi < 4; ++qi) { const int q = dir ? 3 - qi : qi; Hc = Pq[q] * Hc + Hq[q]; Pc = Pq[q] * Pc; }
                } else {
                    float hh = hin;
                    float hme = hin;
#pragma unroll
                    for (int qi = 0; qi < 4; ++qi) { const int q = dir ? 3 - qi : qi; if (q == fq) hme = hh; hh = Pq[q] * hh + Hq[q]; }
                    hin = hh;
#pragma unroll
                    for (int ji = 0; ji < 4; ++ji) { const int jj = dir ? 3 - ji : ji; hme = av[mt][jj] * hme + bv[mt][jj]; hsum[mt][jj] += hme; }
                }
            }
            if (mode == 0 && fq == 0) { LAGG[aidx * 2] = Pc; LAGG[aidx * 2 + 1] = Hc; }
        }
        if (mode == 1) {
#pragma unroll
            for (int mt = 0; mt < 4; ++mt)
#pragma unroll
                for (int jj = 0; jj < 4; ++jj) { const int i = mt * 16 + fq * 4 + jj; const int row = pos_row(false, b, isctx, p0 + i);
                    bf16_t* yp = P + (size_t)row * DINP + C_LRY + ch; *yp = (bf16_t)f2bf(hsum[mt][jj] * bf2f(*yp)); }
        }
    }
    __syncthreads();
}
DEVI void lru_seq(const PW& pw0, int gtid, int nthreads) {
    const PW p{opq64(pw0.ws)};
    float* LAGG = (float*)(p.ws + WS_SM + SM_LAGG);
    for (int g = gtid; g < 4096; g += nthreads) {
        const int ch = g & 511, db = g >> 9;
        float h = 0.f;
        for (int c0 = 0; c0 < NCH; c0 += 17) {
            f32x2 v[17];
#pragma unroll
            for (int u = 0; u < 17; ++u) v[u] = *(const f32x2*)(LAGG + (((size_t)db * NCH + c0 + u) * 512 + ch) * 2);
#pragma unroll
            for (int u = 0; u < 17; ++u) { LAGG[(((size_t)db * NCH + c0 + u) * 512 + ch) * 2] = h; h = v[u][0] * h + v[u][1]; }
        }
    }
}

#define XB_TMO      128
#define XB_XCNT(j)  (256  + 64 * (j))
#define XB_XSUB(j)  (1280 + 64 * (j))
#define XB_XGEN(j)  (2304 + 64 * (j))
#define XB_TOP      3328
#define XB_TOPGEN   3392
#define XCD_BAR_WORDS 3456
#define XB_SPIN_CAP (1u << 22)
DEVI unsigned xb_ld(unsigned* p)              { return __hip_atomic_load(p, __ATOMIC_RELAXED, __HIP_MEMORY_SCOPE_AGENT); }
DEVI unsigned xb_add(unsigned* p, unsigned v) { return __hip_atomic_fetch_add(p, v, __ATOMIC_RELAXED, __HIP_MEMORY_SCOPE_AGENT); }
DEVI unsigned xb_xcc_id() { return (unsigned)__builtin_amdgcn_s_getreg((3 << 11) | 20) & 0xFu; }
#define XB_SPIN(cond, bar) do { unsigned _sp = 0; while (cond) { __builtin_amdgcn_s_sleep(1); \
    if ((++_sp & 255u) == 0u) { if (xb_ld(&(bar)[XB_TMO])) break; if (_sp > XB_SPIN_CAP) { atomicAdd(&(bar)[XB_TMO], 1u); break; } } } } while (0)
DEVI void xcd_barrier_complete(unsigned* bar, unsigned x, unsigned G, unsigned& nloc, unsigned& nx) {
    unsigned sum, cnt, mine, sp = 0u;
    for (;;) {
        sum = 0u; cnt = 0u; mine = 0u;
#pragma unroll
        for (unsigned j = 0; j < 16; ++j) { const unsigned c = xb_ld(&bar[XB_XCNT(j)]); sum += c; cnt += (c > 0u) ? 1u : 0u; mine = (j == x) ? c : mine; }
        if (sum == G) break;
        __builtin_amdgcn_s_sleep(1);
        if ((++sp & 255u) == 0u) { if (xb_ld(&bar[XB_TMO])) break; if (sp > XB_SPIN_CAP) { atomicAdd(&bar[XB_TMO], 1u); break; } }
    }
    nloc = mine > 0u ? mine : 1u; nx = cnt > 0u ? cnt : 1u;
}
DEVI void gsync(unsigned* bar, volatile LAS unsigned* st, int G, int wv) {
    asm volatile("s_waitcnt vmcnt(0)" ::: "memory");
    __syncthreads();
    const int ln = (int)__builtin_amdgcn_mbcnt_hi(~0u, __builtin_amdgcn_mbcnt_lo(~0u, 0u));
    if (wv == 0 && ln == 0) {
        __builtin_amdgcn_s_waitcnt(0);
        const unsigned x = xb_xcc_id();
        unsigned nloc = st[0], nx = st[1];
        if (nloc == 0u) { xcd_barrier_complete(bar, x, (unsigned)G, nloc, nx); st[0] = nloc; st[1] = nx; }
        const unsigned old = xb_add(&bar[XB_XSUB(x)], 1u);
        const unsigned gen = old / nloc;
        if (old + 1u == (gen + 1u) * nloc) {
            __builtin_amdgcn_fence(__ATOMIC_RELEASE, "agent");
            asm volatile("s_waitcnt vmcnt(0)" ::: "memory");
            const unsigned og = xb_add(&bar[XB_TOP], 1u);
            const unsigned tg = og / nx;
            if (og + 1u == (tg + 1u) * nx) xb_add(&bar[XB_TOPGEN], 1u);
            else XB_SPIN(xb_ld(&bar[XB_TOPGEN]) == tg, bar);
            __builtin_amdgcn_fence(__ATOMIC_ACQUIRE, "agent");
            xb_add(&bar[XB_XGEN(x)], 1u);
            asm volatile("s_waitcnt vmcnt(0)" ::: "memory");
        } else {
            XB_SPIN(xb_ld(&bar[XB_XGEN(x)]) == gen, bar);
            __builtin_amdgcn_fence(__ATOMIC_ACQUIRE, "agent");
            asm volatile("s_waitcnt vmcnt(0)" ::: "memory");
        }
    }
    __syncthreads();
}

__global__ void __launch_bounds__(512) mega(Params p) {
    extern __shared__ __attribute__((aligned(16))) unsigned char shm[];
    cg::grid_group grid = cg::this_grid();
    const int wv = __builtin_amdgcn_readfirstlane(threadIdx.x >> 6);
    const int G = gridDim.x, nwaves = G * 8, nthreads = G * 512;
#define TIDS const int tid = MYTID, wid = tid >> 6, lane = tid & 63, gwave = blockIdx.x * 8 + wid, gtid = blockIdx.x * 512 + tid; (void)gtid; (void)gwave; (void)lane;
    LAS unsigned char* lds = (LAS unsigned char*)shm;
#define WSQ unsigned char* ws = opq64(pw.ws); bf16_t* Hb = (bf16_t*)(ws + WS_H); bf16_t* Pb = (bf16_t*)(ws + WS_P); float* Yb = (float*)(ws + WS_Y); (void)Hb; (void)Pb; (void)Yb;

    const PW pw{p.ws};
    unsigned* bar = (unsigned*)p.ws;
    volatile LAS unsigned* xst = (volatile LAS unsigned*)((LAS unsigned char*)shm + (LDS_BYTES - 16));
    if (threadIdx.x == 0) { xst[0] = 0u; xst[1] = 0u; (void)xb_add(&bar[XB_XCNT(xb_xcc_id())], 1u); }
    __syncthreads();
    for (int rep = 0; rep < REP_CVT; ++rep) {
    mod_phase(pw, shm, wv);
    { TIDS convert_phase(pw, 0, shm, gwave, nwaves, wid, lane); }
    }
    grid.sync();
    { TIDS rowwise_phase(pw, 0, MTOT, 0, 0, 0.f, 0, 0, 0, 0, 0, gwave, nwaves, lane); }
    gsync(bar, xst, G, wv);

#pragma unroll 1
    for (int l = 0; l < DEPTH; ++l) {
        const bool last = l == DEPTH - 1;
#pragma unroll 1
        for (int f = 0; f < 2; ++f) {
            if (f == 1) {
                { WSQ pg8::Gemm g{Hb, (const bf16_t*)(ws + WS_WIN), 68, 31, D, D, 1, 0, 0, 0, 0, D, 0}; pg8::Order S; S.init(68, 31, 1, G, blockIdx.x);
                  pg8::EpiInProj E{Pb, DINP}; for (int rep = 0; rep < REP_GEMM; ++rep) pg8::gemm_phase(lds, g, S, E, wv); }
                gsync(bar, xst, G, wv);
#pragma unroll 1
                for (int rep2 = 0; rep2 < REP_PREPSEQ; ++rep2) {
#pragma unroll 1
                for (int rep = 0; rep < REP_PREP; ++rep)
                for (int it = blockIdx.x; it < 2176 + 2176 + 272; it += G) {
                    if (it < 2176) { for (int r3 = 0; r3 < REP_GDNP; ++r3) gdn_prep_item(pw, l, it, shm, wv); }
                    else if (it < 4352) { for (int r3 = 0; r3 < REP_MLP; ++r3) ml_prep_item(pw, l, it - 2176, shm, wv); }
                    else { for (int r3 = 0; r3 < REP_LRU0; ++r3) lru_item(pw, l, it - 4352, 0, shm, wv); }
                }
                gsync(bar, xst, G, wv);
                for (int u = blockIdx.x; u < 256; u += G) gdn_seq_unit(pw, u, shm, wv);
                { TIDS ml_seq(pw, gtid, nthreads); }
                { TIDS lru_seq(pw, gtid, nthreads); }
                gsync(bar, xst, G, wv);
                }
                for (int it = blockIdx.x; it < 1088 + 1088 + 272; it += G) {
                    int ii = it, kind = 0; if (ii >= 1088) { ii -= 1088; kind = 1; if (ii >= 1088) { ii -= 1088; kind = 2; } }
                    const int jj = ii % NCH;
                    if (last && jj < 4) continue;
                    if (kind == 0) gdn_out_item(pw, l, ii, shm, wv); else if (kind == 1) ml_out_item(pw, l, ii, shm, wv); else lru_item(pw, l, ii, 1, shm, wv);
                }
                gsync(bar, xst, G, wv);
                const int nM = last ? 64 : 68;
                { WSQ pg8::Gemm g{Pb, (const bf16_t*)(ws + WS_WBR), nM, 4, 512, DINP, 3, C_MLO, C_LRY, C_DNZ, D * 512, 512, 0}; pg8::Order S; S.init(nM, 4, 3, G, blockIdx.x);
                  pg8::EpiBranch E{Pb, Yb, Hb}; for (int rep = 0; rep < REP_GEMM; ++rep) pg8::gemm_phase(lds, g, S, E, wv); }
                gsync(bar, xst, G, wv);
                { WSQ pg8::Gemm g{Hb, (const bf16_t*)(ws + WS_WOUT), 64, 4, D, D, 1, 0, 0, 0, 0, D, 0}; pg8::Order S; S.init(64, 4, 1, G, blockIdx.x);
                  pg8::EpiF32 E{Yb, D, 0, 0}; for (int rep = 0; rep < REP_GEMM; ++rep) pg8::gemm_phase(lds, g, S, E, wv); }
                if (!last) { WSQ pg8::Gemm g{Hb, (const bf16_t*)(ws + WS_WOUT), 4, 4, 256, D, 4, 0, 0, 0, 256, D, 256}; pg8::Order S; S.init(4, 4, 4, G, blockIdx.x, 64, 1);
                  pg8::EpiF32 E{(float*)(ws + WS_GB), D, MLAT, (size_t)1024 * D}; pg8::gemm_phase(lds, g, S, E, wv); }
                gsync(bar, xst, G, wv);
                { TIDS rowwise_phase(pw, 1, nM * 256, l, 5, 1.f, 3, l, 4, 6, 4, gwave, nwaves, lane); }
                gsync(bar, xst, G, wv);
            }
            const int nM = (last && f == 1) ? 64 : 68;
            { WSQ pg8::Gemm g{Hb, (const bf16_t*)(ws + WS_WGU + f * SZ_WGU), nM, 22, D, D, 1, 0, 0, 0, 0, D, 0}; pg8::Order S; S.init(nM, 22, 1, G, blockIdx.x);
              pg8::EpiSwiGLU E{Pb, DFF}; for (int rep = 0; rep < REP_GU; ++rep) pg8::gemm_phase(lds, g, S, E, wv); }
            gsync(bar, xst, G, wv);
            { WSQ pg8::Gemm g{Pb, (const bf16_t*)(ws + WS_WDN + f * SZ_WDN), 64, 4, DFF, DFF, 1, 0, 0, 0, 0, DFF, 0}; pg8::Order S; S.init(64, 4, 1, G, blockIdx.x);
              pg8::EpiF32 E{Yb, D, 0, 0}; for (int rep = 0; rep < REP_DN; ++rep) pg8::gemm_phase(lds, g, S, E, wv); }
            if (nM == 68) { WSQ pg8::Gemm g{Pb, (const bf16_t*)(ws + WS_WDN + f * SZ_WDN), 4, 4, 256, DFF, 11, 0, 0, 0, 256, DFF, 256}; pg8::Order S; S.init(4, 4, 11, G, blockIdx.x, 64, 1);
              pg8::EpiF32 E{(float*)(ws + WS_GB), D, MLAT, (size_t)1024 * D}; for (int rep = 0; rep < REP_DNC; ++rep) pg8::gemm_phase(lds, g, S, E, wv); }
            gsync(bar, xst, G, wv);
            if (f == 0) { TIDS rowwise_phase(pw, 1, nM * 256, l, 2, 0.5f, 1, l, 2, 3, 11, gwave, nwaves, lane); }
            else if (!last) { { TIDS rowwise_phase(pw, 1, nM * 256, l, 8, 0.5f, 5, l + 1, 0, 0, 11, gwave, nwaves, lane); } for (int rep = 0; rep < REP_CVT; ++rep) { TIDS convert_phase(pw, l + 1, shm, gwave, nwaves, wid, lane); } }
            else { TIDS rowwise_phase(pw, 2, MLAT, l, 8, 0.5f, 5, 0, 0, 0, 0, gwave, nwaves, lane); }
            gsync(bar, xst, G, wv);
        }
    }
}

extern "C" void kernel_launch(void* const* d_in, const int* in_sizes, int n_in, void* d_out, int out_size, void* d_ws, size_t ws_size, hipStream_t stream) {
    static int grid = 0;
    if (grid == 0) {
        if (n_in != 25 || ws_size < WS_END) { fprintf(stderr, "kernel_launch: unexpected n_in %d or ws_size %zu (need %zu)\n", n_in, ws_size, (size_t)WS_END); grid = -1; return; }
        int dev = 0, cus = 0, per_cu = 0;
        hipGetDevice(&dev); hipDeviceGetAttribute(&cus, hipDeviceAttributeMultiprocessorCount, dev);
        if (hipFuncSetAttribute((const void*)mega, hipFuncAttributeMaxDynamicSharedMemorySize, LDS_BYTES) != hipSuccess) { fprintf(stderr, "kernel_launch: hipFuncSetAttribute failed\n"); grid = -1; return; }
        if (hipOccupancyMaxActiveBlocksPerMultiprocessor(&per_cu, (const void*)mega, 512, LDS_BYTES) != hipSuccess || per_cu < 1) { fprintf(stderr, "kernel_launch: occupancy query failed (%d)\n", per_cu); per_cu = 1; }
        (void)hipGetLastError();
        grid = cus * per_cu;
    }
    if (grid < 0) return;
    if (hipMemsetAsync(d_ws, 0, 16384, stream) != hipSuccess) { fprintf(stderr, "kernel_launch: memset failed\n"); return; }
    Params p{};
    for (int i = 0; i < 25; ++i) p.in[i] = (const float*)d_in[i];
    p.out = (float*)d_out; p.ws = (unsigned char*)d_ws;
    void* args[] = {&p};
    hipError_t e = hipLaunchCooperativeKernel((const void*)mega, dim3(grid), dim3(512), args, LDS_BYTES, stream);
    if (e != hipSuccess) fprintf(stderr, "cooperative launch failed: %s (grid %d)\n", hipGetErrorString(e), grid);
}
```

Baseline: 9.172 ms.

## Swizzle transposed LDS tiles, store bf16 Y, split item loops, lighter barriers

Several changes land together. Transposed LDS tiles (sKT, sVT, sWT, sUT) now use an XOR-style swizzled index to cut bank conflicts on the column-wise scatter writes. The W_out and FFN-down GEMM epilogues write the latent Y as bf16 rather than fp32, which halves that traffic but lowers the precision of the residual update. __syncthreads is replaced by an explicit lgkmcnt-wait plus s_barrier, and the LRU item is split into four independent n4 sub-items for better load balance. The mixed prep and output item loops are also split into per-kind loops with staggered start blocks, and a DRY_ROW probe knob is added that is off by default.

Result: no change. 9.145 ms (-0.3%).

```diff
diff --git a/kernel.hip b/kernel.hip
--- a/kernel.hip
+++ b/kernel.hip
@@ -39,7 +39,7 @@
 constexpr size_t WS_YC = WS_SM + SM_LAGG + (size_t)2 * 4 * NCH * 512 * 2 * 4 + 4096;
 constexpr size_t WS_END = WS_YC + (size_t)1024 * D * 4;
 constexpr int LDS_BYTES = 155648;
-constexpr int REP_GU = 1, REP_DN = 1, REP_DNC = 1, REP_GEMM = 1, REP_PREP = 1, REP_PREPSEQ = 1, REP_CVT = 1, REP_GDNP = 1, REP_MLP = 1, REP_LRU0 = 1;
+constexpr int REP_GU = 1, REP_DN = 1, REP_DNC = 1, REP_GEMM = 1, DRY_ROW = 0, REP_PREP = 1, REP_PREPSEQ = 1, REP_CVT = 1, REP_GDNP = 1, REP_MLP = 1, REP_LRU0 = 1;
 
 struct Params { const float* in[25]; float* out; unsigned char* ws; };
 struct PW { unsigned char* ws; };
@@ -67,6 +67,9 @@
 }
 DEVI u32x4 pack8(const float* f) { u32x4 r; r[0] = pk2(f[0], f[1]); r[1] = pk2(f[2], f[3]); r[2] = pk2(f[4], f[5]); r[3] = pk2(f[6], f[7]); return r; }
 DEVI bf16x8 ldfrag(const bf16_t* base, int ld, int row0, int k0, int lane) { return *(const bf16x8*)(base + (row0 + (lane & 15)) * ld + k0 + (lane >> 4) * 8); }
+DEVI int tix(int row, int col) { return row * 72 + ((((col >> 3) + (row >> 3)) & 7) << 3) + (col & 7); }
+DEVI bf16x8 ldfragT(const bf16_t* base, int row0, int k0, int lane) { const int r = row0 + (lane & 15), lg = (k0 >> 3) + (lane >> 4); return *(const bf16x8*)(base + r * 72 + (((lg + (r >> 3)) & 7) << 3)); }
+DEVI void lbar() { asm volatile("s_waitcnt lgkmcnt(0)" ::: "memory"); __builtin_amdgcn_s_barrier(); asm volatile("" ::: "memory"); }
 #define MFMA16(a, b, c) __builtin_amdgcn_mfma_f32_16x16x32_bf16(a, b, c, 0, 0, 0)
 
 namespace pg8 {
@@ -203,6 +206,24 @@
                     for (int n = 0; n < 2; ++n) *(f32x4*)(rowp + bj * HALF + n * 16) = acc[ai][bj][m][n]; }
     }
 };
+struct EpiBf16Y {
+    static constexpr bool PERM = true;
+    bf16_t* O; int ldc;
+    DEVI void operator()(const f32x4 (&acc)[2][2][4][2], const Unit& u, int wr, int wc, int fr, int fq) const {
+        const int row0 = u.pm * BM + wr * 64 + fr;
+#pragma unroll
+        for (int bj = 0; bj < 2; ++bj) { const int c0 = u.pn * BM + bj * HALF + wc * 32 + 8 * fq;
+#pragma unroll
+            for (int ai = 0; ai < 2; ++ai)
+#pragma unroll
+                for (int m = 0; m < 4; ++m) { float v[8];
+#pragma unroll
+                    for (int n = 0; n < 2; ++n)
+#pragma unroll
+                        for (int i = 0; i < 4; ++i) v[n * 4 + i] = acc[ai][bj][m][n][i];
+                    *(u32x4*)(O + (size_t)(row0 + ai * HALF + m * 16) * ldc + c0) = pack8(v); } }
+    }
+};
 struct EpiAtomic {
     static constexpr bool PERM = false;
     float* C; int ldc; int row_base;
@@ -385,9 +406,9 @@
     }
 }
 
-DEVI void rowwise_phase(const PW& pw0, int mode, int nrows, int l, int kgate, float coef, int gpost_i, int ln, int gpre_i, int kshift, int nzc, int gwave, int nwaves, int lane) {
+DEVI void rowwise_phase(const PW& pw0, int mode, int nrows, int l, int kgate, float coef, int gpost_i, int ln, int gpre_i, int kshift, int nzc, int gwave, int nwaves, int lane, int dry = 0) {
     const PW p{opq64(pw0.ws)};
-    float* X = (float*)(p.ws + WS_X); const float* Y0 = (const float*)(p.ws + WS_Y); const float* YC = (const float*)(p.ws + WS_GB); bf16_t* H = (bf16_t*)(p.ws + WS_H);
+    float* X = (float*)(p.ws + WS_X); float* Xw = dry ? (float*)(p.ws + WS_GN) : X; const float* Y0 = (const float*)(p.ws + WS_Y); const float* YC = (const float*)(p.ws + WS_GB); bf16_t* H = dry ? (bf16_t*)(p.ws + WS_GU) : (bf16_t*)(p.ws + WS_H);
     const float* MOD = (const float*)(p.ws + WS_MOD);
     for (int row = gwave; row < nrows; row += nwaves) {
         const int v = row < MLAT ? (row >> 12) : 4;
@@ -398,7 +419,7 @@
             for (int i = 0; i < 4; ++i) x[i] = *(const f32x4*)(src + lane * 4 + 256 * i);
         } else {
             f32x4 y[4]; float ss = 0.f;
-            const float* Y = row < MLAT ? Y0 + (size_t)row * D : YC + (size_t)(row - MLAT) * D;
+            const float* Y = YC + (size_t)(row - MLAT) * D; const bf16_t* Yl = (const bf16_t*)Y0 + (size_t)row * D;
             if (row >= MLAT) {
 #pragma unroll
                 for (int ih = 0; ih < 2; ++ih) {
@@ -415,7 +436,7 @@
                 }
             }
 #pragma unroll
-            for (int i = 0; i < 4; ++i) { if (row < MLAT) y[i] = *(const f32x4*)(Y + lane * 4 + 256 * i); x[i] = *(const f32x4*)(X + (size_t)row * D + lane * 4 + 256 * i); }
+            for (int i = 0; i < 4; ++i) { if (row < MLAT) { const u32x2 r2 = *(const u32x2*)(Yl + lane * 4 + 256 * i); y[i] = (f32x4){__uint_as_float(r2[0] << 16), __uint_as_float(r2[0] & 0xffff0000u), __uint_as_float(r2[1] << 16), __uint_as_float(r2[1] & 0xffff0000u)}; } x[i] = *(const f32x4*)(X + (size_t)row * D + lane * 4 + 256 * i); }
 #pragma unroll
             for (int i = 0; i < 4; ++i) ss += y[i][0] * y[i][0] + y[i][1] * y[i][1] + y[i][2] * y[i][2] + y[i][3] * y[i][3];
             ss = wsum(ss); const float rs = rsqrtf(ss * (1.f / D) + EPS) * coef;
@@ -430,7 +451,7 @@
             continue;
         }
 #pragma unroll
-        for (int i = 0; i < 4; ++i) *(f32x4*)(X + (size_t)row * D + lane * 4 + 256 * i) = x[i];
+        for (int i = 0; i < 4; ++i) *(f32x4*)(Xw + (size_t)row * D + lane * 4 + 256 * i) = x[i];
         float ss = 0.f;
 #pragma unroll
         for (int i = 0; i < 4; ++i) ss += x[i][0] * x[i][0] + x[i][1] * x[i][1] + x[i][2] * x[i][2] + x[i][3] * x[i][3];
@@ -480,10 +501,10 @@
             if (want & 2) *(u32x4*)(sK + t * 136 + cgp * 8) = pack8(a);
             if (want & 4) {
 #pragma unroll
-                for (int e = 0; e < 8; ++e) sKT[(cgp * 8 + e) * 72 + t] = (bf16_t)f2bf(a[e]); }
+                for (int e = 0; e < 8; ++e) sKT[tix(cgp * 8 + e, t)] = (bf16_t)f2bf(a[e]); }
         } else {
 #pragma unroll
-            for (int e = 0; e < 8; ++e) sVT[(cgp * 8 + e) * 72 + t] = (bf16_t)f2bf(a[e]);
+            for (int e = 0; e < 8; ++e) sVT[tix(cgp * 8 + e, t)] = (bf16_t)f2bf(a[e]);
         }
     }
 }
@@ -516,7 +537,7 @@
     float* sc = (float*)(shm + 126976);
     if (wid == 0) gdn_gates(p, P, l, b, c, h, dir, sc, lane);
     gdn_load(P, pin(19) + (size_t)l * 4 * 1536, b, c, h, dir, 2 | 4 | 8, nullptr, sK, sKT, sVT, tid);
-    __syncthreads();
+    lbar();
 #pragma unroll
     for (int ti = 0; ti < 2; ++ti) {
         const int tile = wid * 2 + ti, mt = tile >> 2, nt = tile & 3;
@@ -527,7 +548,7 @@
 #pragma unroll
         for (int j = 0; j < 4; ++j) { const int t = mt * 16 + fq * 4 + j; sTm[t * 68 + s] = s < t ? sc[64 + t] * acc[j] * __expf(sc[t] - sc[s]) : 0.f; }
     }
-    __syncthreads();
+    lbar();
     float* tmpY = (float*)sWT;
     if (wid < 4) {
         const int o = wid * 16, c = lane & 15;
@@ -551,21 +572,21 @@
             for (int t = 0; t < 16; ++t) sTm[(o + t) * 68 + o + c] = x[t] + (t == c ? 1.f : 0.f);
         }
     }
-    __syncthreads();
+    lbar();
     {
         const int blk = tid >> 8, r = (tid >> 4) & 15, c = tid & 15, ib = (blk ? 3 : 1) * 16, jb = ib - 16;
         float y = 0.f;
 #pragma unroll
         for (int s2 = 0; s2 < 16; ++s2) y += sTm[(ib + r) * 68 + jb + s2] * sTm[(jb + s2) * 68 + jb + c];
         tmpY[blk * 272 + r * 17 + c] = y;
-        __syncthreads();
+        lbar();
         float z = 0.f;
 #pragma unroll
         for (int s2 = 0; s2 < 16; ++s2) z += sTm[(ib + r) * 68 + ib + s2] * tmpY[blk * 272 + s2 * 17 + c];
-        __syncthreads();
+        lbar();
         sTm[(ib + r) * 68 + jb + c] = -z;
     }
-    __syncthreads();
+    lbar();
     {
         float y[2];
 #pragma unroll
@@ -575,7 +596,7 @@
             y[u] = a; }
 #pragma unroll
         for (int u = 0; u < 2; ++u) { const int o = tid + 512 * u, r = o >> 5, c = o & 31; tmpY[r * 33 + c] = y[u]; }
-        __syncthreads();
+        lbar();
 #pragma unroll
         for (int u = 0; u < 2; ++u) { const int o = tid + 512 * u, r = o >> 5, c = o & 31; float a = 0.f;
 #pragma unroll 8
@@ -584,13 +605,13 @@
 #pragma unroll
         for (int u = 0; u < 2; ++u) { const int o = tid + 512 * u, r = o >> 5, c = o & 31; sTm[(32 + r) * 68 + c] = -y[u]; }
     }
-    __syncthreads();
+    lbar();
 #pragma unroll
     for (int u = 0; u < 8; ++u) {
         const int o = tid + 512 * u, t = o >> 6, s2 = o & 63; const float xv = sTm[t * 68 + s2], bt = sc[64 + s2];
         sT1[t * 72 + s2] = (bf16_t)f2bf(xv * bt * sc[128 + s2]); sT2[t * 72 + s2] = (bf16_t)f2bf(xv * bt);
     }
-    __syncthreads();
+    lbar();
     bf16_t* GW = (bf16_t*)(p.ws + WS_H) + (size_t)item * 64 * 128;
     bf16_t* GU = (bf16_t*)(p.ws + WS_GU) + (size_t)item * 64 * 128;
     {
@@ -600,16 +621,16 @@
         for (int nt = 0; nt < 4; ++nt) {
             f32x4 aw = (f32x4){0.f, 0.f, 0.f, 0.f}, au = aw;
 #pragma unroll
-            for (int kk = 0; kk < 2; ++kk) { aw = MFMA16(ldfrag(sKT, 72, mt * 16, kk * 32, lane), ldfrag(sT1, 72, nt * 16, kk * 32, lane), aw);
-                au = MFMA16(ldfrag(sVT, 72, mt * 16, kk * 32, lane), ldfrag(sT2, 72, nt * 16, kk * 32, lane), au); }
+            for (int kk = 0; kk < 2; ++kk) { aw = MFMA16(ldfragT(sKT, mt * 16, kk * 32, lane), ldfrag(sT1, 72, nt * 16, kk * 32, lane), aw);
+                au = MFMA16(ldfragT(sVT, mt * 16, kk * 32, lane), ldfrag(sT2, 72, nt * 16, kk * 32, lane), au); }
             const int t = nt * 16 + fr, r0 = mt * 16 + fq * 4; const float dec = sc[192 + t];
             u32x2 w; w[0] = pk2(aw[0], aw[1]); w[1] = pk2(aw[2], aw[3]); *(u32x2*)(GW + t * 128 + r0) = w;
             w[0] = pk2(au[0], au[1]); w[1] = pk2(au[2], au[3]); *(u32x2*)(GU + t * 128 + r0) = w;
 #pragma unroll
-            for (int j = 0; j < 4; ++j) { sWT[(r0 + j) * 72 + t] = (bf16_t)f2bf(aw[j] * dec); sUT[(r0 + j) * 72 + t] = (bf16_t)f2bf(au[j] * dec); }
-        }
-    }
-    __syncthreads();
+            for (int j = 0; j < 4; ++j) { sWT[tix(r0 + j, t)] = (bf16_t)f2bf(aw[j] * dec); sUT[tix(r0 + j, t)] = (bf16_t)f2bf(au[j] * dec); }
+        }
+    }
+    lbar();
     bf16_t* GB = (bf16_t*)(p.ws + WS_GB) + (size_t)item * 128 * 128;
     bf16_t* GN = (bf16_t*)(p.ws + WS_GN) + (size_t)item * 128 * 128;
     {
@@ -619,15 +640,15 @@
         for (int nt = 0; nt < 8; ++nt) {
             f32x4 ab = (f32x4){0.f, 0.f, 0.f, 0.f}, an = ab;
 #pragma unroll
-            for (int kk = 0; kk < 2; ++kk) { ab = MFMA16(ldfrag(sWT, 72, mt * 16, kk * 32, lane), ldfrag(sKT, 72, nt * 16, kk * 32, lane), ab);
-                an = MFMA16(ldfrag(sKT, 72, mt * 16, kk * 32, lane), ldfrag(sUT, 72, nt * 16, kk * 32, lane), an); }
+            for (int kk = 0; kk < 2; ++kk) { ab = MFMA16(ldfragT(sWT, mt * 16, kk * 32, lane), ldfragT(sKT, nt * 16, kk * 32, lane), ab);
+                an = MFMA16(ldfragT(sKT, mt * 16, kk * 32, lane), ldfragT(sUT, nt * 16, kk * 32, lane), an); }
             const int cc = nt * 16 + fr, r0 = mt * 16 + fq * 4;
             u32x2 w; w[0] = pk2(-ab[0], -ab[1]); w[1] = pk2(-ab[2], -ab[3]); *(u32x2*)(GB + cc * 128 + r0) = w;
             w[0] = pk2(an[0], an[1]); w[1] = pk2(an[2], an[3]); *(u32x2*)(GN + cc * 128 + r0) = w;
         }
     }
     if (tid == 0) ((float*)(p.ws + WS_SM + SM_GDEC))[item] = sc[256];
-    __syncthreads();
+    lbar();
 }
 
 DEVI void gdn_seq_unit(const PW& pw0, int unit, unsigned char* shm_in, int wv) {
@@ -666,14 +687,14 @@
                 for (int kk = 0; kk < 4; ++kk) an[u][kk] = *(const bf16x8*)(GB + (size_t)(c + PF) * 16384 + aoff + kk * 32);
                 nn[u] = *(const u32x2*)(GN + (size_t)(c + PF) * 16384 + noff); dn[u] = GDEC[c + PF];
             }
-            __syncthreads();
+            lbar();
             acc[0] = dcur * acc[0] + __uint_as_float(ncur[0] << 16); acc[1] = dcur * acc[1] + __uint_as_float(ncur[0] & 0xffff0000u);
             acc[2] = dcur * acc[2] + __uint_as_float(ncur[1] << 16); acc[3] = dcur * acc[3] + __uint_as_float(ncur[1] & 0xffff0000u);
 #pragma unroll
             for (int kk = 0; kk < 4; ++kk) acc = MFMA16(a[kk], ldfrag(sb, 136, 0, kk * 32, lane), acc);
         }
     }
-    __syncthreads();
+    lbar();
 }
 
 DEVI void gdn_out_item(const PW& pw0, int l, int item, unsigned char* shm_in, int wv) {
@@ -703,7 +724,7 @@
         for (int r = 0; r < 4; ++r) { const int idx = tid + 512 * r, row = idx >> 4, cg8 = (idx & 15) * 8; *(u32x4*)(sST + row * 136 + cg8) = *(const u32x4*)(GS + row * 128 + cg8); }
 #pragma unroll
         for (int r = 0; r < 2; ++r) { const int idx = tid + 512 * r, row = idx >> 4, cg8 = (idx & 15) * 8; *(u32x4*)(sW + row * 136 + cg8) = *(const u32x4*)(GW + row * 128 + cg8); }
-        __syncthreads();
+        lbar();
         {
             const int mt = wid;
 #pragma unroll
@@ -727,7 +748,7 @@
                 for (int jj = 0; jj < 4; ++jj) { const int t = m2 * 16 + fq * 4 + jj; sA2[t * 72 + s] = (bf16_t)f2bf(s <= t ? a[jj] * __expf(sc[t] - sc[s]) : 0.f); }
             }
         }
-        __syncthreads();
+        lbar();
         {
             const int nt = wid;
 #pragma unroll
@@ -744,7 +765,7 @@
                 for (int jj = 0; jj < 4; ++jj) { const int t = mt * 16 + fq * 4 + jj; const int i = dir ? 63 - t : t; if (dir) sO[i * 132 + e] += a[jj]; else sO[i * 132 + e] = a[jj]; }
             }
         }
-        __syncthreads();
+        lbar();
     }
     {
         const int i = tid >> 3, e0 = (tid & 7) * 16;
@@ -764,7 +785,7 @@
             *(u32x4*)(zp + half * 8) = pack8(o);
         }
     }
-    __syncthreads();
+    lbar();
 }
 
 DEVI float ml_gates(const PW& p, const bf16_t* P, int l, int b, int c, int h, int dir, float* sc, int lane) {
@@ -793,21 +814,21 @@
         sc[128 + lane] = __expf(lw - Mc);
         if (lane == 0) { float* msc = (float*)(p.ws + WS_SM + SM_MSC) + item * 2; msc[0] = bT; msc[1] = Mc; }
     }
-    __syncthreads();
+    lbar();
     {
         const int t = tid >> 3, cg8 = (tid & 7) * 8; const int row = tok_row(false, dir, b, c, t);
         float x[8]; unpack8(*(const u32x4*)(P + (size_t)row * DINP + C_MLK + h * 64 + cg8), x);
 #pragma unroll
-        for (int e = 0; e < 8; ++e) sKT[(cg8 + e) * 72 + t] = (bf16_t)f2bf(x[e]);
+        for (int e = 0; e < 8; ++e) sKT[tix(cg8 + e, t)] = (bf16_t)f2bf(x[e]);
     }
 #pragma unroll
     for (int r = 0; r < 2; ++r) {
         const int idx = tid + 512 * r, t = idx >> 4, cg8 = (idx & 15) * 8; const int row = tok_row(false, dir, b, c, t);
         float x[8]; unpack8(*(const u32x4*)(P + (size_t)row * DINP + C_MLV + h * 128 + cg8), x); const float w = sc[128 + t];
 #pragma unroll
-        for (int e = 0; e < 8; ++e) sVT[(cg8 + e) * 72 + t] = (bf16_t)f2bf(x[e] * w);
-    }
-    __syncthreads();
+        for (int e = 0; e < 8; ++e) sVT[tix(cg8 + e, t)] = (bf16_t)f2bf(x[e] * w);
+    }
+    lbar();
     float* KV = (float*)(p.ws + WS_Y) + (size_t)item * 8192;
     {
         const int nt = wid;
@@ -815,14 +836,14 @@
         for (int mt = 0; mt < 4; ++mt) {
             f32x4 a = (f32x4){0.f, 0.f, 0.f, 0.f};
 #pragma unroll
-            for (int kk = 0; kk < 2; ++kk) a = MFMA16(ldfrag(sKT, 72, mt * 16, kk * 32, lane), ldfrag(sVT, 72, nt * 16, kk * 32, lane), a);
+            for (int kk = 0; kk < 2; ++kk) a = MFMA16(ldfragT(sKT, mt * 16, kk * 32, lane), ldfragT(sVT, nt * 16, kk * 32, lane), a);
             *(f32x4*)(KV + (nt * 16 + fr) * 64 + mt * 16 + fq * 4) = a;
         }
     }
     if (tid < 64) { float s = 0.f;
-        for (int t = 0; t < 64; ++t) s += sc[128 + t] * bf2f(sKT[tid * 72 + t]);
+        for (int t = 0; t < 64; ++t) s += sc[128 + t] * bf2f(sKT[tix(tid, t)]);
         ((float*)(p.ws + WS_SM + SM_MN))[item * 64 + tid] = s; }
-    __syncthreads();
+    lbar();
 }
 DEVI void ml_seq(const PW& pw0, int gtid, int nthreads) {
     const PW p{opq64(pw0.ws)};
@@ -890,7 +911,7 @@
             const int idx = tid + 512 * r, t = idx >> 4, cg8 = (idx & 15) * 8; const int row = tok_row(false, dir, b, c, t);
             float x[8]; unpack8(*(const u32x4*)(P + (size_t)row * DINP + C_MLV + h * 128 + cg8), x);
 #pragma unroll
-            for (int e = 0; e < 8; ++e) sVT[(cg8 + e) * 72 + t] = (bf16_t)f2bf(x[e]);
+            for (int e = 0; e < 8; ++e) sVT[tix(cg8 + e, t)] = (bf16_t)f2bf(x[e]);
         }
         {
             const float* CT = (const float*)(p.ws + WS_Y) + (size_t)it2 * 8192;
@@ -898,7 +919,7 @@
             for (int r = 0; r < 4; ++r) { const int idx = tid + 512 * r, e = idx >> 4, d4 = (idx & 15) * 4; const f32x4 v = *(const f32x4*)(CT + e * 64 + d4);
                 u32x2 w; w[0] = pk2(v[0], v[1]); w[1] = pk2(v[2], v[3]); *(u32x2*)(sCT + e * 72 + d4) = w; }
         }
-        __syncthreads();
+        lbar();
 #pragma unroll
         for (int ti = 0; ti < 2; ++ti) {
             const int tile = wid * 2 + ti, m2 = tile >> 2, n2 = tile & 3;
@@ -910,14 +931,14 @@
             for (int jj = 0; jj < 4; ++jj) { const int t = m2 * 16 + fq * 4 + jj;
                 sS[t * 72 + s] = (bf16_t)f2bf(s <= t ? a[jj] * __expf(sc[t] - sc[s] + sc[64 + s] - sc[128 + t]) : 0.f); }
         }
-        __syncthreads();
+        lbar();
         if (tid < 64) {
             float ds = 0.f, qn = 0.f;
             for (int s = 0; s < 64; ++s) { ds += bf2f(sS[tid * 72 + s]); qn += bf2f(sQ[tid * 72 + s]) * sc[320 + s]; }
             const float den = ds + sc[192 + tid] * qn;
             sc[256 + tid] = 1.f / fmaxf(fabsf(den), __expf(-sc[128 + tid]));
         }
-        __syncthreads();
+        lbar();
         {
             const int nt = wid;
 #pragma unroll
@@ -928,14 +949,14 @@
 #pragma unroll
                 for (int jj = 0; jj < 4; ++jj) a[jj] *= sc[192 + mt * 16 + fq * 4 + jj];
 #pragma unroll
-                for (int kk = 0; kk < 2; ++kk) a = MFMA16(ldfrag(sS, 72, mt * 16, kk * 32, lane), ldfrag(sVT, 72, nt * 16, kk * 32, lane), a);
+                for (int kk = 0; kk < 2; ++kk) a = MFMA16(ldfrag(sS, 72, mt * 16, kk * 32, lane), ldfragT(sVT, nt * 16, kk * 32, lane), a);
                 const int e = nt * 16 + fr;
 #pragma unroll
                 for (int jj = 0; jj < 4; ++jj) { const int t = mt * 16 + fq * 4 + jj; const int i = dir ? 63 - t : t; const float hv = a[jj] * sc[256 + t];
                     if (dir) sO[i * 132 + e] += hv; else sO[i * 132 + e] = hv; }
             }
         }
-        __syncthreads();
+        lbar();
     }
     {
         const int i = tid >> 3, e0 = (tid & 7) * 16;
@@ -955,14 +976,14 @@
             *(u32x4*)(op + half * 8) = pack8(o);
         }
     }
-    __syncthreads();
+    lbar();
 }
 
 DEVI void lru_item(const PW& pw0, int l, int item, int mode, unsigned char* shm_in, int wv) {
     const PW p{opq64(pw0.ws)};
     unsigned char* shm = opq(shm_in);
     const int tid = MYTID, wid = __builtin_amdgcn_readfirstlane(tid >> 6), lane = tid & 63, fr = lane & 15, fq = lane >> 4;
-    const int j = item % NCH, b = item / NCH; const bool isctx = j < 4;
+    const int n4 = item & 3, j = (item >> 2) % NCH, b = (item >> 2) / NCH; const bool isctx = j < 4;
     bf16_t* P = (bf16_t*)(p.ws + WS_P);
     bf16_t* sX = (bf16_t*)shm;
     const int p0 = (isctx ? j : j - 4) * 64;
@@ -987,12 +1008,11 @@
             *(u32x4*)(sX + (i0 + i) * 520 + ch) = pack8(a);
         }
     }
-    __syncthreads();
+    lbar();
     const int blk = wid;
     const bf16_t* WL = (const bf16_t*)(p.ws + WS_WLRU);
     float* LAGG = (float*)(p.ws + WS_SM + SM_LAGG);
-#pragma unroll 1
-    for (int n4 = 0; n4 < 4; ++n4) {
+    {
         const int ch = blk * 64 + n4 * 16 + fr;
         float hsum[4][4];
 #pragma unroll
@@ -1059,7 +1079,7 @@
                     bf16_t* yp = P + (size_t)row * DINP + C_LRY + ch; *yp = (bf16_t)f2bf(hsum[mt][jj] * bf2f(*yp)); }
         }
     }
-    __syncthreads();
+    lbar();
 }
 DEVI void lru_seq(const PW& pw0, int gtid, int nthreads) {
     const PW p{opq64(pw0.ws)};
@@ -1167,10 +1187,10 @@
                 for (int rep2 = 0; rep2 < REP_PREPSEQ; ++rep2) {
 #pragma unroll 1
                 for (int rep = 0; rep < REP_PREP; ++rep)
-                for (int it = blockIdx.x; it < 2176 + 2176 + 272; it += G) {
-                    if (it < 2176) { for (int r3 = 0; r3 < REP_GDNP; ++r3) gdn_prep_item(pw, l, it, shm, wv); }
-                    else if (it < 4352) { for (int r3 = 0; r3 < REP_MLP; ++r3) ml_prep_item(pw, l, it - 2176, shm, wv); }
-                    else { for (int r3 = 0; r3 < REP_LRU0; ++r3) lru_item(pw, l, it - 4352, 0, shm, wv); }
+                {
+                    for (int it = blockIdx.x; it < 2176; it += G) gdn_prep_item(pw, l, it, shm, wv);
+                    for (int it = (blockIdx.x + G / 2) % G; it < 2176; it += G) ml_prep_item(pw, l, it, shm, wv);
+                    for (int it = (blockIdx.x + G / 4) % G; it < 1088; it += G) lru_item(pw, l, it, 0, shm, wv);
                 }
                 gsync(bar, xst, G, wv);
                 for (int u = blockIdx.x; u < 256; u += G) gdn_seq_unit(pw, u, shm, wv);
@@ -1178,23 +1198,20 @@
                 { TIDS lru_seq(pw, gtid, nthreads); }
                 gsync(bar, xst, G, wv);
                 }
-                for (int it = blockIdx.x; it < 1088 + 1088 + 272; it += G) {
-                    int ii = it, kind = 0; if (ii >= 1088) { ii -= 1088; kind = 1; if (ii >= 1088) { ii -= 1088; kind = 2; } }
-                    const int jj = ii % NCH;
-                    if (last && jj < 4) continue;
-                    if (kind == 0) gdn_out_item(pw, l, ii, shm, wv); else if (kind == 1) ml_out_item(pw, l, ii, shm, wv); else lru_item(pw, l, ii, 1, shm, wv);
-                }
+                for (int it = blockIdx.x; it < 1088; it += G) { if (last && (it % NCH) < 4) continue; gdn_out_item(pw, l, it, shm, wv); }
+                for (int it = (blockIdx.x + G / 4) % G; it < 1088; it += G) { if (last && (it % NCH) < 4) continue; ml_out_item(pw, l, it, shm, wv); }
+                for (int it = (blockIdx.x + G / 2) % G; it < 1088; it += G) { if (last && ((it >> 2) % NCH) < 4) continue; lru_item(pw, l, it, 1, shm, wv); }
                 gsync(bar, xst, G, wv);
                 const int nM = last ? 64 : 68;
                 { WSQ pg8::Gemm g{Pb, (const bf16_t*)(ws + WS_WBR), nM, 4, 512, DINP, 3, C_MLO, C_LRY, C_DNZ, D * 512, 512, 0}; pg8::Order S; S.init(nM, 4, 3, G, blockIdx.x);
                   pg8::EpiBranch E{Pb, Yb, Hb}; for (int rep = 0; rep < REP_GEMM; ++rep) pg8::gemm_phase(lds, g, S, E, wv); }
                 gsync(bar, xst, G, wv);
                 { WSQ pg8::Gemm g{Hb, (const bf16_t*)(ws + WS_WOUT), 64, 4, D, D, 1, 0, 0, 0, 0, D, 0}; pg8::Order S; S.init(64, 4, 1, G, blockIdx.x);
-                  pg8::EpiF32 E{Yb, D, 0, 0}; for (int rep = 0; rep < REP_GEMM; ++rep) pg8::gemm_phase(lds, g, S, E, wv); }
+                  pg8::EpiBf16Y E{(bf16_t*)Yb, D}; for (int rep = 0; rep < REP_GEMM; ++rep) pg8::gemm_phase(lds, g, S, E, wv); }
                 if (!last) { WSQ pg8::Gemm g{Hb, (const bf16_t*)(ws + WS_WOUT), 4, 4, 256, D, 4, 0, 0, 0, 256, D, 256}; pg8::Order S; S.init(4, 4, 4, G, blockIdx.x, 64, 1);
                   pg8::EpiF32 E{(float*)(ws + WS_GB), D, MLAT, (size_t)1024 * D}; pg8::gemm_phase(lds, g, S, E, wv); }
                 gsync(bar, xst, G, wv);
-                { TIDS rowwise_phase(pw, 1, nM * 256, l, 5, 1.f, 3, l, 4, 6, 4, gwave, nwaves, lane); }
+                { TIDS if (DRY_ROW) { rowwise_phase(pw, 1, nM * 256, l, 5, 1.f, 3, l, 4, 6, 4, gwave, nwaves, lane, 1); } rowwise_phase(pw, 1, nM * 256, l, 5, 1.f, 3, l, 4, 6, 4, gwave, nwaves, lane); }
                 gsync(bar, xst, G, wv);
             }
             const int nM = (last && f == 1) ? 64 : 68;
@@ -1202,12 +1219,12 @@
               pg8::EpiSwiGLU E{Pb, DFF}; for (int rep = 0; rep < REP_GU; ++rep) pg8::gemm_phase(lds, g, S, E, wv); }
             gsync(bar, xst, G, wv);
             { WSQ pg8::Gemm g{Pb, (const bf16_t*)(ws + WS_WDN + f * SZ_WDN), 64, 4, DFF, DFF, 1, 0, 0, 0, 0, DFF, 0}; pg8::Order S; S.init(64, 4, 1, G, blockIdx.x);
-              pg8::EpiF32 E{Yb, D, 0, 0}; for (int rep = 0; rep < REP_DN; ++rep) pg8::gemm_phase(lds, g, S, E, wv); }
+              pg8::EpiBf16Y E{(bf16_t*)Yb, D}; for (int rep = 0; rep < REP_DN; ++rep) pg8::gemm_phase(lds, g, S, E, wv); }
             if (nM == 68) { WSQ pg8::Gemm g{Pb, (const bf16_t*)(ws + WS_WDN + f * SZ_WDN), 4, 4, 256, DFF, 11, 0, 0, 0, 256, DFF, 256}; pg8::Order S; S.init(4, 4, 11, G, blockIdx.x, 64, 1);
               pg8::EpiF32 E{(float*)(ws + WS_GB), D, MLAT, (size_t)1024 * D}; for (int rep = 0; rep < REP_DNC; ++rep) pg8::gemm_phase(lds, g, S, E, wv); }
             gsync(bar, xst, G, wv);
-            if (f == 0) { TIDS rowwise_phase(pw, 1, nM * 256, l, 2, 0.5f, 1, l, 2, 3, 11, gwave, nwaves, lane); }
-            else if (!last) { { TIDS rowwise_phase(pw, 1, nM * 256, l, 8, 0.5f, 5, l + 1, 0, 0, 11, gwave, nwaves, lane); } for (int rep = 0; rep < REP_CVT; ++rep) { TIDS convert_phase(pw, l + 1, shm, gwave, nwaves, wid, lane); } }
+            if (f == 0) { TIDS if (DRY_ROW) { rowwise_phase(pw, 1, nM * 256, l, 2, 0.5f, 1, l, 2, 3, 11, gwave, nwaves, lane, 1); } rowwise_phase(pw, 1, nM * 256, l, 2, 0.5f, 1, l, 2, 3, 11, gwave, nwaves, lane); }
+            else if (!last) { { TIDS if (DRY_ROW) { rowwise_phase(pw, 1, nM * 256, l, 8, 0.5f, 5, l + 1, 0, 0, 11, gwave, nwaves, lane, 1); } rowwise_phase(pw, 1, nM * 256, l, 8, 0.5f, 5, l + 1, 0, 0, 11, gwave, nwaves, lane); } for (int rep = 0; rep < REP_CVT; ++rep) { TIDS convert_phase(pw, l + 1, shm, gwave, nwaves, wid, lane); } }
             else { TIDS rowwise_phase(pw, 2, MLAT, l, 8, 0.5f, 5, 0, 0, 0, 0, gwave, nwaves, lane); }
             gsync(bar, xst, G, wv);
         }
```
